# Optimization experiments

Measured on AMD Instinct MI355X. Metric: run time of the kernel, lower is better.

Reference implementation:

```python
import math
import jax, jax.numpy as jnp
from jax import lax


D_MODEL = 1024
BATCH = 8
SEQ = 4096
DEPTH = 1
DEC_BATCH = 2
DEC_SEQ = 8192

HEAD_DIM = 64
N_ATTN_HEADS = 8
ATTN_WIDTH = N_ATTN_HEADS * HEAD_DIM
ROT_DIM = HEAD_DIM // 4
ROPE_THETA = 500000.0
DILATED_PATTERNS = ((128, 1), (512, 4), (2048, 16))
N_SSM_HEADS = 8
SSM_HEAD_DIM = 64
SSM_WIDTH = N_SSM_HEADS * SSM_HEAD_DIM
SSM_GROUPS = 2
D_STATE = 128
CONV_K = 5
CHUNK = 128
CONV_CH = SSM_WIDTH + 2 * SSM_GROUPS * D_STATE
MIX_WIDTH = ATTN_WIDTH + SSM_WIDTH
IN_SIZES = (ATTN_WIDTH, ATTN_WIDTH, ATTN_WIDTH, SSM_WIDTH, SSM_WIDTH,
            SSM_GROUPS * D_STATE, SSM_GROUPS * D_STATE, N_SSM_HEADS, N_SSM_HEADS)
IN_WIDTH = 3 * ATTN_WIDTH + 2 * SSM_WIDTH + 2 * SSM_GROUPS * D_STATE + 2 * N_SSM_HEADS
N_EXPERTS = 16
CAPACITY_FACTOR = 2
D_FF_EXPERT = 2816
ALPHA = (2.0 * DEPTH) ** 0.25
BETA = (8.0 * DEPTH) ** -0.25
LN_EPS = 1e-5
RMS_EPS = 1e-5


def layer_norm(x, g, b):
    xf = x.astype(jnp.float32)
    mu = jnp.mean(xf, axis=-1, keepdims=True)
    var = jnp.mean(jnp.square(xf - mu), axis=-1, keepdims=True)
    return ((xf - mu) * lax.rsqrt(var + LN_EPS) * g.astype(jnp.float32) + b.astype(jnp.float32)).astype(x.dtype)


def partial_rotary(t, pos):
    half = ROT_DIM // 2
    inv = ROPE_THETA ** (-jnp.arange(half, dtype=jnp.float32) * 2.0 / ROT_DIM)
    ang = pos.astype(jnp.float32)[:, None] * inv[None, :]
    cos = jnp.cos(ang)[None, :, None, :].astype(t.dtype)
    sin = jnp.sin(ang)[None, :, None, :].astype(t.dtype)
    t1 = t[..., :half]
    t2 = t[..., half:ROT_DIM]
    return jnp.concatenate([t1 * cos - t2 * sin, t2 * cos + t1 * sin, t[..., ROT_DIM:]], axis=-1)


def dilated_window_attention(q, k, v, window, dil):
    b, s, h, e = q.shape
    half = window // (2 * dil)
    L = s // dil
    nb = -(-L // half)
    Lp = nb * half

    def to_sub(t):
        t = t.reshape(b, L, dil, h, e).transpose(0, 2, 1, 3, 4)
        t = jnp.pad(t, ((0, 0), (0, 0), (0, Lp - L), (0, 0), (0, 0)))
        return t.reshape(b, dil, nb, half, h, e)

    def band(t):
        tp = jnp.pad(t, ((0, 0), (0, 0), (1, 1), (0, 0), (0, 0), (0, 0)))
        return jnp.concatenate([tp[:, :, :-2], tp[:, :, 1:-1], tp[:, :, 2:]], axis=3)

    qs = to_sub(q)
    kb = band(to_sub(k))
    vb = band(to_sub(v))
    qpos = jnp.arange(nb)[:, None] * half + jnp.arange(half)[None, :]
    kpos = (jnp.arange(nb)[:, None] - 1) * half + jnp.arange(3 * half)[None, :]
    mask = ((jnp.abs(qpos[:, :, None] - kpos[:, None, :]) <= half)
            & (kpos[:, None, :] >= 0) & (kpos[:, None, :] < L))
    scores = jnp.einsum('bdnqhe,bdnkhe->bdnhqk', qs, kb,
                        preferred_element_type=jnp.float32) * (e ** -0.5)
    scores = jnp.where(mask[None, None, :, None], scores, -jnp.inf)
    lse = jax.nn.logsumexp(scores, axis=-1)
    p = jnp.exp(scores - lse[..., None])
    o = jnp.einsum('bdnhqk,bdnkhe->bdnqhe', p, vb.astype(jnp.float32))
    o = o.reshape(b, dil, Lp, h, e)[:, :, :L].transpose(0, 2, 1, 3, 4).reshape(b, s, h, e)
    lse = lse.transpose(0, 1, 2, 4, 3).reshape(b, dil, Lp, h)[:, :, :L]
    lse = lse.transpose(0, 2, 1, 3).reshape(b, s, h)
    return o, lse


def centred_dwconv(u, w, bias):
    out = lax.conv_general_dilated(u, w[:, None, :].astype(u.dtype), window_strides=(1,),
                                   padding=[(CONV_K // 2, CONV_K // 2)],
                                   dimension_numbers=('NWC', 'WIO', 'NWC'),
                                   feature_group_count=u.shape[-1])
    return out + bias.astype(u.dtype)


def ssd_scan(x, dt, A, Bm, Cm):
    b, s, h, p = x.shape
    g = Bm.shape[2]
    r = h // g
    n = Bm.shape[3]
    nc = s // CHUNK
    xc = x.astype(jnp.float32).reshape(b, nc, CHUNK, g, r, p)
    dtc = dt.reshape(b, nc, CHUNK, g, r)
    Bc = Bm.astype(jnp.float32).reshape(b, nc, CHUNK, g, n)
    Cc = Cm.astype(jnp.float32).reshape(b, nc, CHUNK, g, n)
    a_cs = jnp.cumsum(dtc * A.reshape(g, r), axis=2)
    xdt = xc * dtc[..., None]
    diff = a_cs[:, :, :, None] - a_cs[:, :, None, :]
    tri = jnp.tril(jnp.ones((CHUNK, CHUNK), dtype=bool))[:, :, None, None]
    Lm = jnp.exp(jnp.where(tri, diff, -jnp.inf))
    cb = jnp.einsum('bclgn,bcsgn->bclsg', Cc, Bc)
    y_diag = jnp.einsum('bclsgr,bcsgrp->bclgrp', cb[..., None] * Lm, xdt)
    decay_to_end = jnp.exp(a_cs[:, :, -1:] - a_cs)
    states = jnp.einsum('bclgn,bclgr,bclgrp->bcgrpn', Bc, decay_to_end, xdt)
    chunk_decay = jnp.exp(a_cs[:, :, -1])

    def step(prev, inp):
        st, dec = inp
        return prev * dec[..., None, None] + st, prev

    init = jnp.zeros((b, g, r, p, n), jnp.float32)
    _, prev_states = lax.scan(step, init, (states.swapaxes(0, 1), chunk_decay.swapaxes(0, 1)))
    prev_states = prev_states.swapaxes(0, 1)
    y_off = jnp.einsum('bclgn,bcgrpn,bclgr->bclgrp', Cc, prev_states, jnp.exp(a_cs))
    return (y_diag + y_off).reshape(b, s, h, p)


def hybrid_mixer(x, w_in, conv_w, conv_b, dt_bias, a_log, d_skip, ssm_norm_w, w_out):
    b, s, _ = x.shape
    proj = x @ w_in
    cuts = []
    acc = 0
    for sz in IN_SIZES[:-1]:
        acc += sz
        cuts.append(acc)
    q, k, v, z, xs, Bs, Cs, dtf, dtb = jnp.split(proj, cuts, axis=-1)

    pos = jnp.arange(s)
    q = partial_rotary(q.reshape(b, s, N_ATTN_HEADS, HEAD_DIM), pos)
    k = partial_rotary(k.reshape(b, s, N_ATTN_HEADS, HEAD_DIM), pos)
    v = v.reshape(b, s, N_ATTN_HEADS, HEAD_DIM)
    outs = []
    lses = []
    for window, dil in DILATED_PATTERNS:
        o_i, l_i = dilated_window_attention(q, k, v, window, dil)
        outs.append(o_i)
        lses.append(l_i)
    wts = jax.nn.softmax(jnp.stack(lses, axis=0), axis=0)
    attn = jnp.sum(wts[..., None] * jnp.stack(outs, axis=0), axis=0)
    attn = attn.reshape(b, s, ATTN_WIDTH).astype(x.dtype)

    xBC = jax.nn.silu(centred_dwconv(jnp.concatenate([xs, Bs, Cs], axis=-1), conv_w, conv_b))
    xs, Bs, Cs = jnp.split(xBC, [SSM_WIDTH, SSM_WIDTH + SSM_GROUPS * D_STATE], axis=-1)
    xh = xs.reshape(b, s, N_SSM_HEADS, SSM_HEAD_DIM)
    Bg = Bs.reshape(b, s, SSM_GROUPS, D_STATE)
    Cg = Cs.reshape(b, s, SSM_GROUPS, D_STATE)
    dtb32 = dt_bias.astype(jnp.float32)
    dt_f = jax.nn.softplus(dtf.astype(jnp.float32) + dtb32[0])
    dt_b = jax.nn.softplus(dtb.astype(jnp.float32) + dtb32[1])
    A = -jnp.exp(a_log.astype(jnp.float32))
    rev = lambda t: jnp.flip(t, axis=1)
    y_f = ssd_scan(xh, dt_f, A[0], Bg, Cg)
    y_b = rev(ssd_scan(rev(xh), rev(dt_b), A[1], rev(Bg), rev(Cg)))
    y = y_f + y_b + d_skip.astype(jnp.float32)[:, None] * xh.astype(jnp.float32)
    y = y.reshape(b, s, SSM_WIDTH) * jax.nn.silu(z.astype(jnp.float32))
    y = y * lax.rsqrt(jnp.mean(jnp.square(y), axis=-1, keepdims=True) + RMS_EPS) * ssm_norm_w.astype(jnp.float32)

    return jnp.concatenate([attn, y.astype(x.dtype)], axis=-1) @ w_out


def expert_choice_ffn(x, w_router, w_gate, w_up, w_down):
    b, s, d = x.shape
    T = b * s
    cap = CAPACITY_FACTOR * T // N_EXPERTS
    h = x.reshape(T, d)
    aff = jax.nn.softmax((h @ w_router).astype(jnp.float32), axis=-1)
    gate_vals, tok_idx = lax.top_k(aff.T, cap)
    xg = h[tok_idx]
    hid = jax.nn.silu(jnp.einsum('ecd,edf->ecf', xg, w_gate)) * jnp.einsum('ecd,edf->ecf', xg, w_up)
    out = jnp.einsum('ecf,efd->ecd', hid, w_down) * gate_vals[..., None].astype(x.dtype)
    y = jnp.zeros_like(h).at[tok_idx.reshape(-1)].add(out.reshape(-1, d))
    return y.reshape(b, s, d)


def setup_inputs(seed: int = 0) -> dict:
    key = jax.random.key(seed)
    ks = jax.random.split(key, 20)
    f32 = jnp.float32
    x_prompt = jax.random.normal(ks[0], (BATCH, SEQ, D_MODEL), f32)
    x_sample = jax.random.normal(ks[1], (DEC_BATCH, DEC_SEQ, D_MODEL), f32)
    w_in = jax.random.normal(ks[2], (DEPTH, D_MODEL, IN_WIDTH), f32) * D_MODEL ** -0.5
    conv_w = jax.random.normal(ks[3], (DEPTH, CONV_K, CONV_CH), f32) * CONV_K ** -0.5
    conv_b = 0.02 * jax.random.normal(ks[4], (DEPTH, CONV_CH), f32)
    u = jax.random.uniform(ks[5], (DEPTH, 2, N_SSM_HEADS), f32)
    dt0 = jnp.exp(u * (math.log(0.1) - math.log(1e-3)) + math.log(1e-3))
    dt_bias = dt0 + jnp.log(-jnp.expm1(-dt0))
    a_log = jnp.log(jax.random.uniform(ks[6], (DEPTH, 2, N_SSM_HEADS), f32, minval=1.0, maxval=16.0))
    d_skip = 1.0 + 0.1 * jax.random.normal(ks[7], (DEPTH, N_SSM_HEADS), f32)
    ssm_norm_w = 1.0 + 0.1 * jax.random.normal(ks[8], (DEPTH, SSM_WIDTH), f32)
    w_out = jax.random.normal(ks[9], (DEPTH, MIX_WIDTH, D_MODEL), f32) * (MIX_WIDTH ** -0.5) * BETA
    ln1_g = 1.0 + 0.1 * jax.random.normal(ks[10], (DEPTH, D_MODEL), f32)
    ln1_b = 0.02 * jax.random.normal(ks[11], (DEPTH, D_MODEL), f32)
    w_router = jax.random.normal(ks[12], (DEPTH, D_MODEL, N_EXPERTS), f32) * D_MODEL ** -0.5
    w_gate = jax.random.normal(ks[13], (DEPTH, N_EXPERTS, D_MODEL, D_FF_EXPERT), f32) * D_MODEL ** -0.5
    w_up = jax.random.normal(ks[14], (DEPTH, N_EXPERTS, D_MODEL, D_FF_EXPERT), f32) * D_MODEL ** -0.5
    w_down = jax.random.normal(ks[15], (DEPTH, N_EXPERTS, D_FF_EXPERT, D_MODEL), f32) * (D_FF_EXPERT ** -0.5) * BETA
    ln2_g = 1.0 + 0.1 * jax.random.normal(ks[16], (DEPTH, D_MODEL), f32)
    ln2_b = 0.02 * jax.random.normal(ks[17], (DEPTH, D_MODEL), f32)
    return {'x_prompt': x_prompt, 'x_sample': x_sample, 'w_in': w_in, 'conv_w': conv_w,
            'conv_b': conv_b, 'dt_bias': dt_bias, 'a_log': a_log, 'd_skip': d_skip,
            'ssm_norm_w': ssm_norm_w, 'w_out': w_out, 'ln1_g': ln1_g, 'ln1_b': ln1_b,
            'w_router': w_router, 'w_gate': w_gate, 'w_up': w_up, 'w_down': w_down,
            'ln2_g': ln2_g, 'ln2_b': ln2_b}


def reference(x_prompt, x_sample, w_in, conv_w, conv_b, dt_bias, a_log, d_skip, ssm_norm_w,
              w_out, ln1_g, ln1_b, w_router, w_gate, w_up, w_down, ln2_g, ln2_b):
    def trunk(x):
        for l in range(DEPTH):
            mix = hybrid_mixer(x, w_in[l], conv_w[l], conv_b[l], dt_bias[l], a_log[l],
                               d_skip[l], ssm_norm_w[l], w_out[l])
            x = layer_norm(ALPHA * x + mix, ln1_g[l], ln1_b[l])
            ffn = expert_choice_ffn(x, w_router[l], w_gate[l], w_up[l], w_down[l])
            x = layer_norm(ALPHA * x + ffn, ln2_g[l], ln2_b[l])
        return x

    y_prompt = trunk(x_prompt)
    y_sample = trunk(x_sample)
    return (y_prompt, y_sample)
```

## Files before the change

kernel.hip:

```cpp
#include <hip/hip_runtime.h>
#include <hip/hip_cooperative_groups.h>
#include <cstdio>
#include <cstdint>
namespace cg = cooperative_groups;

#define DI __device__ __forceinline__
#define LAS __attribute__((address_space(3)))
typedef unsigned short bf16_t;
typedef short bf16x8 __attribute__((ext_vector_type(8)));
typedef short s16x4 __attribute__((ext_vector_type(4)));
typedef float f32x4 __attribute__((ext_vector_type(4)));
typedef unsigned u32x4 __attribute__((ext_vector_type(4)));
typedef unsigned u32x2 __attribute__((ext_vector_type(2)));
typedef int i32x4 __attribute__((ext_vector_type(4)));
typedef int i32x8 __attribute__((ext_vector_type(8)));

constexpr int TT = 49152;
constexpr int TP = 32768;
constexpr int DM = 1024;
constexpr int INW = 3088;
constexpr int FF = 2816;
constexpr int NE = 16;
constexpr int SLOTS_E = 6144;
constexpr float ALPHA = 1.189207115002721f;
constexpr float LN_EPS = 1e-5f, RMS_EPS = 1e-5f;

constexpr size_t MiB = 1u << 20;
constexpr size_t TILE_ELEMS = (size_t)TT * 256;
constexpr size_t TILE_BYTES = TILE_ELEMS * 2;
constexpr size_t WS_WI = 0;
constexpr size_t WS_WO = 6 * MiB;
constexpr size_t WS_DT = 8 * MiB;
constexpr size_t WS_ROPE = 11 * MiB;
constexpr size_t WS_AFF = 12 * MiB;
constexpr size_t WS_IDX = 15 * MiB;
constexpr size_t WS_GATE = 15 * MiB + 512 * 1024;
constexpr size_t WS_P = 20 * MiB;
constexpr size_t WS_XC = 308 * MiB;
constexpr size_t WS_XB = 404 * MiB;
constexpr size_t WS_MIX = WS_XB;
constexpr size_t WS_YF = WS_P + 8 * TILE_BYTES;
constexpr size_t WS_YB = WS_P + 10 * TILE_BYTES;
constexpr size_t WS_INV = 16 * MiB;
constexpr size_t WS_WD = 20 * MiB;
constexpr size_t WS_WGU = 108 * MiB;
constexpr size_t WS_EO = 212 * MiB;
constexpr size_t WS_X1B = 308 * MiB;
constexpr size_t WS_HID = 404 * MiB;
constexpr size_t WS_END = 668 * MiB;

constexpr int LDS_BYTES = 147456;
constexpr int NTHR = 512;

DI unsigned f2bf(float f) { unsigned u = __float_as_uint(f); return (u + 0x7fffu + ((u >> 16) & 1u)) >> 16; }
typedef float f32x2v __attribute__((ext_vector_type(2)));
typedef __bf16 bf16x2v __attribute__((ext_vector_type(2)));
DI unsigned pk2(float lo, float hi) { const f32x2v f = {lo, hi}; return __builtin_bit_cast(unsigned, __builtin_convertvector(f, bf16x2v)); }
DI unsigned pk4_f8(float a, float b, float c, float d) { int w = 0; w = __builtin_amdgcn_cvt_pk_fp8_f32(a, b, w, false); w = __builtin_amdgcn_cvt_pk_fp8_f32(c, d, w, true); return (unsigned)w; }
DI i32x8 cat8(bf16x8 lo, bf16x8 hi) { const i32x4 a = __builtin_bit_cast(i32x4, lo), b = __builtin_bit_cast(i32x4, hi); return __builtin_shufflevector(a, b, 0, 1, 2, 3, 4, 5, 6, 7); }
constexpr float WGU_SCALE = 32.0f, WD_SCALE = 64.0f;
DI float bflo(unsigned u) { return __uint_as_float(u << 16); }
DI float bfhi(unsigned u) { return __uint_as_float(u & 0xffff0000u); }
DI float wave_sum(float v) {
#pragma unroll
    for (int o = 1; o < 64; o <<= 1) v += __shfl_xor(v, o);
    return v;
}
DI void st_tr8_pair(LAS bf16_t* base, int stride, int colpair, int lane, const u32x4 v) {
    const unsigned px = __shfl_xor(v.x, 1), py = __shfl_xor(v.y, 1), pz = __shfl_xor(v.z, 1), pw = __shfl_xor(v.w, 1);
    const bool odd = (lane & 1) != 0;
    const unsigned d0 = odd ? ((px >> 16) | (v.x & 0xffff0000u)) : ((v.x & 0xffffu) | (px << 16));
    const unsigned d1 = odd ? ((py >> 16) | (v.y & 0xffff0000u)) : ((v.y & 0xffffu) | (py << 16));
    const unsigned d2 = odd ? ((pz >> 16) | (v.z & 0xffff0000u)) : ((v.z & 0xffffu) | (pz << 16));
    const unsigned d3 = odd ? ((pw >> 16) | (v.w & 0xffff0000u)) : ((v.w & 0xffffu) | (pw << 16));
    LAS unsigned* wp = (LAS unsigned*)(base + (odd ? stride : 0)) + colpair;
    wp[0] = d0; wp[stride] = d1; wp[2 * stride] = d2; wp[3 * stride] = d3;
}
DI float silu_f(float x) { return x * __builtin_amdgcn_rcpf(1.0f + __expf(-x)); }
#define LDS_WAIT() asm volatile("s_waitcnt lgkmcnt(0)" ::: "memory")

struct Params { const float* in[18]; float* out; unsigned char* ws; };
DI int lane_id() { int l = (int)__builtin_amdgcn_mbcnt_hi(~0u, __builtin_amdgcn_mbcnt_lo(~0u, 0u)); asm volatile("" : "+v"(l)); return l; }
#define TIDX(wave_) ((wave_) * 64 + lane_id())

DI const float* xrow_ptr(const Params& p, int t) { return t < TP ? p.in[0] + (size_t)t * DM : p.in[1] + (size_t)(t - TP) * DM; }

namespace pg8 {
constexpr int BM = 256, BK = 64, HALF = 128, HTB = HALF * BK * 2, NXCD = 8, WGM = 8;
DI int lds_byte(int r, int c) { const int st = (r >> 4) * 2 + (c >> 5), rr = r & 15, cc = c & 31, ob = rr * 64 + cc * 2; return st * 1024 + (ob ^ (((ob >> 9) & 1) << 5)); }
DI void stage_rc(int b, int& R, int& C) { const int st = b / 1024, sb = b % 1024, swz = sb ^ (((sb >> 9) & 1) << 5); R = (st >> 1) * 16 + swz / 64; C = (st & 1) * 32 + (swz % 64) / 2; }
DI int perm32(int rho) { const int n = rho >> 4, i = rho & 15; return 8 * (i >> 2) + 4 * n + (i & 3); }

struct Unit { int pm, pn, bt; };

DI int xcd_remap(int L, int nwg) { const int q = nwg / NXCD, r = nwg % NXCD, xcd = L % NXCD, off = L / NXCD; return (xcd < r ? xcd * (q + 1) : r * (q + 1) + (xcd - r) * q) + off; }

struct SchedPlain {
    int nM, nN, nwg, G, c;
    DI void init(int M, int N, int G_, int c_) { nM = M / BM; nN = N / BM; nwg = nM * nN; G = G_; c = c_; }
    DI bool next(int i, Unit& u) const {
        const int L = i * G + c; if (L >= nwg) return false;
        const int wgid = xcd_remap(L, nwg);
        const int nig = WGM * nN, gid = wgid / nig, fm = gid * WGM, gsz = (nM - fm) < WGM ? (nM - fm) : WGM;
        u.pm = fm + ((wgid % nig) % gsz); u.pn = (wgid % nig) / gsz; u.bt = u.pn; return true;
    }
    DI int arow(const Unit& u, int r) const { return u.pm * BM + r; }
};
template <int NPN, bool GATHER> struct SchedGrouped {
    int G, c; const int* idx;
    DI bool next(int i, Unit& u) const {
        constexpr int PER_E = 24 * NPN, NWG = NE * PER_E;
        const int L = i * G + c; if (L >= NWG) return false;
        const int wgid = xcd_remap(L, NWG);
        const int e = wgid / PER_E, rem = wgid % PER_E;
        const int gid = rem / (8 * NPN), w2 = rem % (8 * NPN);
        u.pm = e * 24 + gid * 8 + (w2 % 8); u.pn = w2 / 8; u.bt = e * NPN + u.pn; return true;
    }
    DI int arow(const Unit& u, int r) const { if (GATHER) return idx[u.pm * BM + r]; else return u.pm * BM + r; }
};

template <class Epi, class Sched, bool F8 = false>
DI void gemm_phase(LAS unsigned char* lds, const bf16_t* Ag, const bf16_t* Btg, const int K, const Sched& S, const Epi& E, const int wave_in) {
    const int tid = TIDX(wave_in), wid = wave_in, lane = tid & 63, wr = wid >> 2, wc = wid & 3, fr = lane & 15, fq = lane >> 4;
    const int nt = K / BK;
    unsigned voffB[2];
#pragma unroll
    for (int i = 0; i < 2; ++i) { int R, C; stage_rc(tid * 16 + i * 8192, R, C); const int Rb = Epi::PERM ? ((R & ~31) + perm32(R & 31)) : R;
        voffB[i] = (unsigned)(Rb * K + C) * 2u; }
    const unsigned rowbytes = (unsigned)K * 2u;
    const size_t kstep = (size_t)(BK * 2);
    const size_t hstep = (size_t)HALF * K * 2;
    const size_t tstep = 2 * hstep;
    const unsigned ldsw = (unsigned)wid * 1024u;
    const int aoff = lds_byte(wr * 64 + fr, fq * 8), boff = lds_byte(wc * 32 + fr, fq * 8);
#define PG8_SA(b, h) (((b) * 2 + (h)) * HTB)
#define PG8_SB(b, h) ((4 + (b) * 2 + (h)) * HTB)
#define PG8_STAGE(bufoff, gbase, voff) do { _Pragma("unroll") for (int _i = 0; _i < 2; ++_i) \
        __builtin_amdgcn_global_load_lds((const unsigned*)((const char*)(gbase) + (voff)[_i]), (LAS unsigned*)(lds + (bufoff) + ldsw + _i * 8192), 16, 0, 0); } while (0)
#define PG8_STAGEA(bufoff, o0, o1, kb) do { \
        __builtin_amdgcn_global_load_lds((const unsigned*)((const char*)Ag + (size_t)(o0) + (size_t)(kb)), (LAS unsigned*)(lds + (bufoff) + ldsw), 16, 0, 0); \
        __builtin_amdgcn_global_load_lds((const unsigned*)((const char*)Ag + (size_t)(o1) + (size_t)(kb)), (LAS unsigned*)(lds + (bufoff) + ldsw + 8192), 16, 0, 0); } while (0)
#define PG8_LDA(dst, b, h) do { _Pragma("unroll") for (int m = 0; m < 4; ++m) _Pragma("unroll") for (int k = 0; k < 2; ++k) dst[m][k] = *(const LAS bf16x8*)(lds + PG8_SA(b, h) + aoff + m * 2048 + k * 1024); } while (0)
#define PG8_LDB(dst, b, h) do { _Pragma("unroll") for (int n = 0; n < 2; ++n) _Pragma("unroll") for (int k = 0; k < 2; ++k) dst[n][k] = *(const LAS bf16x8*)(lds + PG8_SB(b, h) + boff + n * 2048 + k * 1024); } while (0)
#define PG8_MMA(ai, bj, At, Bt) do { __builtin_amdgcn_s_setprio(1); _Pragma("unroll") for (int m = 0; m < 4; ++m) _Pragma("unroll") for (int n = 0; n < 2; ++n) { \
        if constexpr (F8) { acc[ai][bj][m][n] = __builtin_amdgcn_mfma_scale_f32_16x16x128_f8f6f4(cat8(Bt[n][0], Bt[n][1]), cat8(At[m][0], At[m][1]), acc[ai][bj][m][n], 0, 0, 0, 0, 0, 0); } \
        else { _Pragma("unroll") for (int k = 0; k < 2; ++k) acc[ai][bj][m][n] = __builtin_amdgcn_mfma_f32_16x16x32_bf16(Bt[n][k], At[m][k], acc[ai][bj][m][n], 0, 0, 0); } } \
        __builtin_amdgcn_s_setprio(0); } while (0)
#define PG8_WAIT_V(n) asm volatile("s_waitcnt vmcnt(" #n ")" ::: "memory")
#define PG8_WAIT_L(n) asm volatile("s_waitcnt lgkmcnt(" #n ")" ::: "memory")
#define PG8_BAR __builtin_amdgcn_s_barrier()
#define PG8_SCHED __builtin_amdgcn_sched_barrier(0)
#define PG8_OFFS(u, o00, o01, o10, o11) do { int R0_, C0_, R1_, C1_; const int t2_ = TIDX(wid); stage_rc(t2_ * 16, R0_, C0_); stage_rc(t2_ * 16 + 8192, R1_, C1_); \
        o00 = (unsigned)S.arow(u, R0_) * rowbytes + (unsigned)C0_ * 2u; o01 = (unsigned)S.arow(u, R1_) * rowbytes + (unsigned)C1_ * 2u; \
        o10 = (unsigned)S.arow(u, HALF + R0_) * rowbytes + (unsigned)C0_ * 2u; o11 = (unsigned)S.arow(u, HALF + R1_) * rowbytes + (unsigned)C1_ * 2u; } while (0)
    Unit cur, nxt; int ui = 0;
    if (!S.next(0, cur)) return;
    f32x4 acc[2][2][4][2];
#pragma unroll
    for (int a = 0; a < 2; ++a)
#pragma unroll
        for (int b = 0; b < 2; ++b)
#pragma unroll
            for (int m = 0; m < 4; ++m)
#pragma unroll
                for (int n = 0; n < 2; ++n) acc[a][b][m][n] = (f32x4){0.f, 0.f, 0.f, 0.f};
    bf16x8 At[4][2], B0[2][2], B1[2][2];
    unsigned c00, c01, c10, c11;
    PG8_OFFS(cur, c00, c01, c10, c11);
    const char* cB = (const char*)Btg + (size_t)cur.bt * tstep;
    PG8_STAGE(PG8_SB(0, 0), cB, voffB); PG8_STAGE(PG8_SB(0, 1), cB + hstep, voffB); PG8_STAGEA(PG8_SA(0, 0), c00, c01, 0); PG8_STAGEA(PG8_SA(0, 1), c10, c11, 0);
    if (wr == 1) PG8_BAR;
    PG8_WAIT_V(2); PG8_BAR;
    PG8_STAGE(PG8_SB(1, 0), cB + kstep, voffB); PG8_STAGEA(PG8_SA(1, 0), c00, c01, kstep); PG8_STAGE(PG8_SB(1, 1), cB + hstep + kstep, voffB);
    PG8_WAIT_V(6); PG8_BAR;
    for (;;) {
        const bool has_next = S.next(ui + 1, nxt);
        const char* nB = has_next ? (const char*)Btg + (size_t)nxt.bt * tstep : cB;
        for (int t = 0; t < nt; t += 2) {
            const bool last = (t == nt - 2);
            const size_t kb1 = (size_t)(t + 1) * kstep;
            const size_t kb2 = last ? 0 : (size_t)(t + 2) * kstep, kb3 = kb2 + kstep;
            const char* b2 = last ? nB : cB + (size_t)(t + 2) * kstep; const char* b3 = b2 + kstep;
            PG8_LDB(B0, 0, 0); PG8_LDB(B1, 0, 1); PG8_SCHED; PG8_LDA(At, 0, 0); PG8_STAGEA(PG8_SA(1, 1), c10, c11, kb1);
            PG8_WAIT_V(8); PG8_WAIT_L(0); PG8_BAR; PG8_MMA(0, 0, At, B0); PG8_MMA(0, 1, At, B1); PG8_BAR; PG8_SCHED;
            if (last && has_next) { PG8_OFFS(nxt, c00, c01, c10, c11); }
            PG8_LDA(At, 0, 1); PG8_STAGE(PG8_SB(0, 0), b2, voffB); PG8_STAGE(PG8_SB(0, 1), b2 + hstep, voffB); PG8_STAGEA(PG8_SA(0, 0), c00, c01, kb2);
            PG8_WAIT_V(8); PG8_WAIT_L(0); PG8_BAR; PG8_MMA(1, 0, At, B0); PG8_MMA(1, 1, At, B1); PG8_BAR; PG8_SCHED;
            PG8_LDB(B0, 1, 0); PG8_LDB(B1, 1, 1); PG8_SCHED; PG8_LDA(At, 1, 0); PG8_STAGEA(PG8_SA(0, 1), c10, c11, kb2);
            PG8_WAIT_V(8); PG8_WAIT_L(0); PG8_BAR; PG8_MMA(0, 0, At, B0); PG8_MMA(0, 1, At, B1); PG8_BAR; PG8_SCHED;
            PG8_LDA(At, 1, 1); PG8_STAGE(PG8_SB(1, 0), b3, voffB); PG8_STAGE(PG8_SB(1, 1), b3 + hstep, voffB); PG8_STAGEA(PG8_SA(1, 0), c00, c01, kb3);
            PG8_WAIT_V(8); PG8_WAIT_L(0); PG8_BAR; PG8_MMA(1, 0, At, B0); PG8_MMA(1, 1, At, B1); PG8_BAR; PG8_SCHED;
        }
        if (wr == 0) PG8_BAR;
        { const int l2 = lane_id(); E(acc, cur, wr, wc, l2 & 15, l2 >> 4); }
        if (!has_next) break;
#pragma unroll
        for (int a = 0; a < 2; ++a)
#pragma unroll
            for (int b = 0; b < 2; ++b)
#pragma unroll
                for (int m = 0; m < 4; ++m)
#pragma unroll
                    for (int n = 0; n < 2; ++n) acc[a][b][m][n] = (f32x4){0.f, 0.f, 0.f, 0.f};
        cur = nxt; cB = nB; ++ui;
        if (wr == 1) PG8_BAR;
    }
    PG8_WAIT_V(0);
    PG8_BAR;
#undef PG8_SA
#undef PG8_SB
#undef PG8_STAGE
#undef PG8_STAGEA
#undef PG8_LDA
#undef PG8_LDB
#undef PG8_MMA
#undef PG8_WAIT_V
#undef PG8_WAIT_L
#undef PG8_BAR
#undef PG8_SCHED
#undef PG8_OFFS
}

struct EpiProj {
    static constexpr bool PERM = true;
    bf16_t* P; const float* rope;
    DI void operator()(const f32x4 (&acc)[2][2][4][2], const Unit& u, int wr, int wc, int fr, int fq) const {
        bf16_t* base = P + (size_t)u.pn * TILE_ELEMS;
        const bool rot = (u.pn < 4) && ((wc & 1) == 0);
#pragma unroll
        for (int ai = 0; ai < 2; ++ai)
#pragma unroll
            for (int m = 0; m < 4; ++m) {
                const int row = u.pm * BM + ai * HALF + wr * 64 + m * 16 + fr;
                asm volatile("" ::: "memory");
                f32x4 cs0 = {1.f, 1.f, 1.f, 1.f}, cs1 = cs0, sn0 = {0.f, 0.f, 0.f, 0.f}, sn1 = sn0;
                if (rot && fq < 2) {
                    const int s = row < TP ? (row & 4095) : (row & 8191);
                    const f32x4* rp = (const f32x4*)(rope + (size_t)s * 16);
                    cs0 = rp[0]; cs1 = rp[1]; sn0 = rp[2]; sn1 = rp[3];
                    if (fq == 0) { sn0 = -sn0; sn1 = -sn1; }
                }
#pragma unroll
                for (int bj = 0; bj < 2; ++bj) {
                    f32x4 v0 = acc[ai][bj][m][0], v1 = acc[ai][bj][m][1];
                    if (rot) {
                        f32x4 o0, o1;
#pragma unroll
                        for (int j = 0; j < 4; ++j) { o0[j] = __shfl_xor(v0[j], 16); o1[j] = __shfl_xor(v1[j], 16); }
                        if (fq < 2) { v0 = v0 * cs0 + o0 * sn0; v1 = v1 * cs1 + o1 * sn1; }
                    }
                    u32x4 w; w.x = pk2(v0[0], v0[1]); w.y = pk2(v0[2], v0[3]); w.z = pk2(v1[0], v1[1]); w.w = pk2(v1[2], v1[3]);
                    *(u32x4*)(base + (size_t)row * 256 + bj * HALF + wc * 32 + 8 * fq) = w;
                }
            }
    }
};
struct EpiOut {
    static constexpr bool PERM = false;
    Params p;
    DI void operator()(const f32x4 (&acc)[2][2][4][2], const Unit& u, int wr, int wc, int fr, int fq) const {
#pragma unroll
        for (int ai = 0; ai < 2; ++ai)
#pragma unroll
            for (int m = 0; m < 4; ++m) {
                const int row = u.pm * BM + ai * HALF + wr * 64 + m * 16 + fr;
                const float* xr = xrow_ptr(p, row); float* orow = p.out + (size_t)row * DM;
#pragma unroll
                for (int bj = 0; bj < 2; ++bj)
#pragma unroll
                    for (int n = 0; n < 2; ++n) {
                        const int col = u.pn * BM + bj * HALF + wc * 32 + 16 * n + 4 * fq;
                        const f32x4 xv = *(const f32x4*)(xr + col);
                        *(f32x4*)(orow + col) = xv * ALPHA + acc[ai][bj][m][n];
                    }
            }
    }
};
struct EpiGU {
    static constexpr bool PERM = true;
    unsigned char* H;
    DI void operator()(const f32x4 (&acc)[2][2][4][2], const Unit& u, int wr, int wc, int fr, int fq) const {
#pragma unroll
        for (int ai = 0; ai < 2; ++ai)
#pragma unroll
            for (int m = 0; m < 4; ++m) {
                const int row = u.pm * BM + ai * HALF + wr * 64 + m * 16 + fr;
                const f32x4 g0 = acc[ai][0][m][0], g1 = acc[ai][0][m][1], u0 = acc[ai][1][m][0], u1 = acc[ai][1][m][1];
                f32x4 h0, h1;
#pragma unroll
                for (int j = 0; j < 4; ++j) { h0[j] = silu_f(g0[j] * (1.0f / WGU_SCALE)) * (u0[j] * (1.0f / WGU_SCALE)); h1[j] = silu_f(g1[j] * (1.0f / WGU_SCALE)) * (u1[j] * (1.0f / WGU_SCALE)); }
                u32x2 w; w.x = pk4_f8(h0[0], h0[1], h0[2], h0[3]); w.y = pk4_f8(h1[0], h1[1], h1[2], h1[3]);
                *(u32x2*)(H + (size_t)row * FF + u.pn * 128 + wc * 32 + 8 * fq) = w;
            }
    }
};
struct EpiDown {
    static constexpr bool PERM = true;
    bf16_t* eo; const float* gate;
    DI void operator()(const f32x4 (&acc)[2][2][4][2], const Unit& u, int wr, int wc, int fr, int fq) const {
#pragma unroll
        for (int ai = 0; ai < 2; ++ai)
#pragma unroll
            for (int m = 0; m < 4; ++m) {
                const int slot = u.pm * BM + ai * HALF + wr * 64 + m * 16 + fr;
                const float gv = gate[slot] * (1.0f / WD_SCALE);
                bf16_t* orow = eo + (size_t)slot * DM + u.pn * BM + wc * 32 + 8 * fq;
#pragma unroll
                for (int bj = 0; bj < 2; ++bj) {
                    const f32x4 v0 = acc[ai][bj][m][0] * gv, v1 = acc[ai][bj][m][1] * gv;
                    u32x4 w; w.x = pk2(v0[0], v0[1]); w.y = pk2(v0[2], v0[3]); w.z = pk2(v1[0], v1[1]); w.w = pk2(v1[2], v1[3]);
                    *(u32x4*)(orow + bj * HALF) = w;
                }
            }
    }
};
}

DI void transpose_item(const float* W, int ldw, int k0, int n0, bf16_t* WT, int ldt, int drow0, LAS float* scr, int lane) {
#pragma unroll 8
    for (int i = 0; i < 32; ++i) { const int kk = 2 * i + (lane >> 5); scr[kk * 33 + (lane & 31)] = W[(size_t)(k0 + kk) * ldw + n0 + (lane & 31)]; }
    LDS_WAIT();
    const int c = lane & 7;
#pragma unroll
    for (int j = 0; j < 4; ++j) { const int n = (lane >> 3) + 8 * j; const LAS float* s = scr + (8 * c) * 33 + n;
        u32x4 o; o.x = pk2(s[0 * 33], s[1 * 33]); o.y = pk2(s[2 * 33], s[3 * 33]); o.z = pk2(s[4 * 33], s[5 * 33]); o.w = pk2(s[6 * 33], s[7 * 33]);
        *(u32x4*)(WT + (size_t)(drow0 + n) * ldt + k0 + 8 * c) = o; }
    LDS_WAIT();
}

DI void transpose_item_f8(const float* W, int ldw, int k0, int n0, unsigned char* WT, int ldt, int drow0, float scale, LAS float* scr, int lane) {
#pragma unroll 8
    for (int i = 0; i < 32; ++i) { const int kk = 2 * i + (lane >> 5); scr[kk * 33 + (lane & 31)] = W[(size_t)(k0 + kk) * ldw + n0 + (lane & 31)] * scale; }
    LDS_WAIT();
    const int c = lane & 7;
#pragma unroll
    for (int j = 0; j < 4; ++j) { const int n = (lane >> 3) + 8 * j; const LAS float* sp = scr + (8 * c) * 33 + n;
        u32x2 o; o.x = pk4_f8(sp[0 * 33], sp[1 * 33], sp[2 * 33], sp[3 * 33]); o.y = pk4_f8(sp[4 * 33], sp[5 * 33], sp[6 * 33], sp[7 * 33]);
        *(u32x2*)(WT + (size_t)(drow0 + n) * ldt + k0 + 8 * c) = o; }
    LDS_WAIT();
}

DI void sincos_small(double r, double& s, double& c) {
    const double r2 = r * r; double ss = 1.0, cc = 1.0;
#pragma unroll
    for (int n = 12; n >= 1; --n) { ss = 1.0 - ss * r2 * (1.0 / (double)((2 * n) * (2 * n + 1))); cc = 1.0 - cc * r2 * (1.0 / (double)((2 * n - 1) * (2 * n))); }
    s = r * ss; c = cc;
}

DI void dot16(const f32x4 (&v)[4], const LAS float* wT, int lane, float (&r)[16]) {
#pragma unroll
    for (int e = 0; e < 16; ++e) {
        float a = 0.f;
        if ((e & 1) == 0) asm volatile("" ::: "memory");
#pragma unroll
        for (int j = 0; j < 4; ++j) { const f32x4 w = *(const LAS f32x4*)(wT + e * 1024 + 256 * j + 4 * lane); a += v[j][0] * w[0] + v[j][1] * w[1] + v[j][2] * w[2] + v[j][3] * w[3]; }
        r[e] = wave_sum(a);
    }
}

DI void phase0(const Params& p, LAS unsigned char* lds, int gw, int NGW, int wave, int lane) {
    const int tid = TIDX(wave);
    {
        LAS float* scr = (LAS float*)(lds + wave * 16384);
        for (int it = gw; it < 2048; it += NGW) {
            if (it < 1536) { const int kb = it / 96, nb = it % 96; transpose_item(p.in[2], INW, 64 * kb, 32 * nb, (bf16_t*)(p.ws + WS_WI), DM, 32 * nb, scr, lane); }
            else { const int r = it - 1536, kb = r / 32, nb = r % 32; transpose_item(p.in[9], DM, 64 * kb, 32 * nb, (bf16_t*)(p.ws + WS_WO), DM, 32 * nb, scr, lane); }
        }
    }
    {
        float* rope = (float*)(p.ws + WS_ROPE);
        const float invf[8] = {1.0f, 0.1939227432012558f, 0.03760603070259094f, 0.007292664609849453f, 0.0014142135623842478f, 0.00027424818836152554f, 5.318296098266728e-05f, 1.0313386155758053e-05f};
        for (int id = blockIdx.x * NTHR + tid; id < 8192 * 8; id += gridDim.x * NTHR) {
            const int pos = id >> 3, i = id & 7;
            float inv = invf[0];
#pragma unroll
            for (int k = 1; k < 8; ++k) inv = (i == k) ? invf[k] : inv;
            const float ang = (float)pos * inv;
            const double x = (double)ang; const double kq = rint(x * 0.15915494309189535); const double r = x - kq * 6.283185307179586476925;
            double s, c; sincos_small(r, s, c);
            rope[pos * 16 + i] = (float)c; rope[pos * 16 + 8 + i] = (float)s;
        }
    }
    __syncthreads();
    LAS float* wT = (LAS float*)lds;
    for (int id = tid; id < 16384; id += NTHR) { const int k = id >> 4, e = id & 15; wT[e * 1024 + k] = p.in[2][(size_t)k * INW + 3072 + e]; }
    __syncthreads();
    const float* dtb = p.in[5];
    float bias = 0.f;
    if (lane < 16) bias = dtb[lane];
    bf16_t* xb = (bf16_t*)(p.ws + WS_XB); float* dtout = (float*)(p.ws + WS_DT);
    for (int t = gw; t < TT; t += NGW) {
        const f32x4* xr = (const f32x4*)xrow_ptr(p, t) + lane;
        f32x4 v[4];
#pragma unroll
        for (int j = 0; j < 4; ++j) v[j] = xr[64 * j];
        u32x2* o8 = (u32x2*)(xb + (size_t)t * DM) + lane;
#pragma unroll
        for (int j = 0; j < 4; ++j) { u32x2 w; w.x = pk2(v[j][0], v[j][1]); w.y = pk2(v[j][2], v[j][3]); o8[64 * j] = w; }
        float r[16]; dot16(v, wT, lane, r);
        float mine = 0.f;
#pragma unroll
        for (int e = 0; e < 16; ++e) mine = (lane == e) ? r[e] : mine;
        if (lane < 16) { const float z = mine + bias; dtout[(size_t)t * 16 + lane] = fmaxf(z, 0.f) + log1pf(__expf(-fabsf(z))); }
    }
}

DI void conv_phase(const Params& p, int wave) {
    const int tid = blockIdx.x * NTHR + TIDX(wave), nthr = gridDim.x * NTHR;
    const int c = tid & 127, ch = 8 * c, tile = ch >> 8, cit = ch & 255;
    const float* cw = p.in[3]; const float* cb = p.in[4];
    float w[5][8], b[8];
#pragma unroll
    for (int j = 0; j < 5; ++j)
#pragma unroll
        for (int e = 0; e < 8; ++e) w[j][e] = cw[j * 1024 + ch + e];
#pragma unroll
    for (int e = 0; e < 8; ++e) b[e] = cb[ch + e];
    const bf16_t* src = (const bf16_t*)(p.ws + WS_P) + (size_t)(8 + tile) * TILE_ELEMS + cit;
    bf16_t* dst = (bf16_t*)(p.ws + WS_XC) + (size_t)tile * TILE_ELEMS + cit;
    for (int it = tid; it < TT * 128; it += nthr) {
        const int t = it >> 7;
        const int S = t < TP ? 4096 : 8192, s = t & (S - 1);
        float a[8];
#pragma unroll
        for (int e = 0; e < 8; ++e) a[e] = b[e];
#pragma unroll
        for (int j = 0; j < 5; ++j) {
            const int sj = s + j - 2;
            if (sj >= 0 && sj < S) {
                const u32x4 v = *(const u32x4*)(src + (size_t)(t + j - 2) * 256);
                a[0] += bflo(v.x) * w[j][0]; a[1] += bfhi(v.x) * w[j][1]; a[2] += bflo(v.y) * w[j][2]; a[3] += bfhi(v.y) * w[j][3];
                a[4] += bflo(v.z) * w[j][4]; a[5] += bfhi(v.z) * w[j][5]; a[6] += bflo(v.w) * w[j][6]; a[7] += bfhi(v.w) * w[j][7];
            }
        }
        u32x4 o; o.x = pk2(silu_f(a[0]), silu_f(a[1])); o.y = pk2(silu_f(a[2]), silu_f(a[3])); o.z = pk2(silu_f(a[4]), silu_f(a[5])); o.w = pk2(silu_f(a[6]), silu_f(a[7]));
        *(u32x4*)(dst + (size_t)t * 256) = o;
    }
}

DI bf16x8 tr_pair(const LAS bf16_t* lo, const LAS bf16_t* hi) {
    const s16x4 a = __builtin_amdgcn_ds_read_tr16_b64_v4i16((LAS s16x4*)lo), b = __builtin_amdgcn_ds_read_tr16_b64_v4i16((LAS s16x4*)hi);
    return __builtin_shufflevector(a, b, 0, 1, 2, 3, 4, 5, 6, 7);
}
DI void attn_step_params(int sidx, int p0, int& d, int& base, int& nk, int& kbase, bool& actA, bool& actB) {
    const int pi = sidx < 12 ? 0 : (sidx < 18 ? 1 : 2);
    const int st = sidx - (pi == 0 ? 0 : (pi == 1 ? 12 : (sidx < 23 ? 18 : 23)));
    d = 1 << (2 * pi); base = p0 - 64 * d + (sidx >= 23 ? 8 : 0); nk = pi == 0 ? 377 : (pi == 1 ? 191 : 144); kbase = 32 * st;
    actA = sidx < 23; actB = sidx < 18 || sidx >= 23;
}
DI void attn_phase(const Params& p, LAS unsigned char* lds, int gw, int NGW, int wave, int lane) {
    LAS bf16_t* Vn0 = (LAS bf16_t*)(lds + wave * 9216);
    const bf16_t* Pb = (const bf16_t*)(p.ws + WS_P);
    bf16_t* mix = (bf16_t*)(p.ws + WS_MIX);
    const int c = lane & 15, q = lane >> 4, qp = (lane & 15) >> 2, pp = lane & 3;
    for (int wi = gw; wi < 12288; wi += NGW) {
        const int head = wi & 7, qg = wi >> 3;
        const int t0 = (qg >> 3) * 256 + (qg & 7);
        const int S = t0 < TP ? 4096 : 8192, sbase = t0 & ~(S - 1), p0 = t0 - sbase;
        const int hoff = (head & 3) * 64;
        const bf16_t* Qt = Pb + (size_t)(0 + (head >> 2)) * TILE_ELEMS + hoff;
        const bf16_t* Kt = Pb + (size_t)(2 + (head >> 2)) * TILE_ELEMS + hoff;
        const bf16_t* Vg = Pb + (size_t)(4 + (head >> 2)) * TILE_ELEMS + hoff;
        bf16x8 qf[2][2];
#pragma unroll
        for (int X = 0; X < 2; ++X) { const bf16_t* qrow = Qt + (size_t)(t0 + 8 * X + 16 * c) * 256;
#pragma unroll
            for (int ks = 0; ks < 2; ++ks) {
                const u32x4 w = *(const u32x4*)(qrow + 32 * ks + 8 * q); constexpr float QS = 0.125f * 1.4426950408889634f;
                u32x4 o; o.x = pk2(bflo(w.x) * QS, bfhi(w.x) * QS); o.y = pk2(bflo(w.y) * QS, bfhi(w.y) * QS); o.z = pk2(bflo(w.z) * QS, bfhi(w.z) * QS); o.w = pk2(bflo(w.w) * QS, bfhi(w.w) * QS);
                qf[X][ks] = __builtin_bit_cast(bf16x8, o); } }
        f32x4 O[2][4];
#pragma unroll
        for (int X = 0; X < 2; ++X)
#pragma unroll
            for (int d4 = 0; d4 < 4; ++d4) O[X][d4] = (f32x4){0.f, 0.f, 0.f, 0.f};
        float mrun[2] = {-1e30f, -1e30f}, lsum[2] = {0.f, 0.f};
        u32x4 vb[3][4]; bf16x8 kb[3][2][2];
#define ATT_LOADS(sidx_, V_, K_) do { int d_, base_, nk_, kbase_; bool a_, b_; attn_step_params(sidx_, p0, d_, base_, nk_, kbase_, a_, b_); \
            _Pragma("unroll") for (int i = 0; i < 4; ++i) { const int id = lane + 64 * i, key = id >> 3, dc = id & 7; \
                int pos = base_ + d_ * (kbase_ + key); pos = pos < 0 ? 0 : (pos > S - 1 ? S - 1 : pos); \
                V_[i] = *(const u32x4*)(Vg + (size_t)(sbase + pos) * 256 + 8 * dc); } \
            _Pragma("unroll") for (int kt = 0; kt < 2; ++kt) { int pos = base_ + d_ * (kbase_ + 16 * kt + c); pos = pos < 0 ? 0 : (pos > S - 1 ? S - 1 : pos); \
                const bf16_t* krow = Kt + (size_t)(sbase + pos) * 256; K_[kt][0] = *(const bf16x8*)(krow + 8 * q); K_[kt][1] = *(const bf16x8*)(krow + 32 + 8 * q); } } while (0)
        ATT_LOADS(0, vb[0], kb[0]);
        ATT_LOADS(1, vb[1], kb[1]);
#pragma unroll
        for (int i = 0; i < 4; ++i) { const int id = lane + 64 * i; *(LAS u32x4*)(Vn0 + (id >> 3) * 72 + 8 * (id & 7)) = vb[0][i]; }
        for (int s3 = 0; s3 < 30; s3 += 3) {
#pragma unroll
          for (int u = 0; u < 3; ++u) {
            const int sidx = s3 + u;
            if (sidx + 2 < 28) ATT_LOADS(sidx + 2, vb[(u + 2) % 3], kb[(u + 2) % 3]);
            if (sidx < 28) {
            int d, base, nk, kbase; bool act[2]; attn_step_params(sidx, p0, d, base, nk, kbase, act[0], act[1]);
            const int win = 64 * d;
            bf16x8 vf[4];
            { const LAS bf16_t* Vn = Vn0 + (sidx & 1) * 2304;
#pragma unroll
              for (int d4 = 0; d4 < 4; ++d4) { const LAS bf16_t* vr = Vn + (4 * q + qp) * 72 + 16 * d4 + 4 * pp; vf[d4] = tr_pair(vr, vr + 16 * 72); } }
            if (sidx + 1 < 28) { LAS bf16_t* Vw = Vn0 + ((sidx + 1) & 1) * 2304;
#pragma unroll
              for (int i = 0; i < 4; ++i) { const int id = lane + 64 * i; *(LAS u32x4*)(Vw + (id >> 3) * 72 + 8 * (id & 7)) = vb[(u + 1) % 3][i]; } }
            f32x4 sc[2][2];
#pragma unroll
            for (int X = 0; X < 2; ++X)
#pragma unroll
                for (int kt = 0; kt < 2; ++kt) {
                    f32x4 a = {0.f, 0.f, 0.f, 0.f};
                    a = __builtin_amdgcn_mfma_f32_16x16x32_bf16(kb[u][kt][0], qf[X][0], a, 0, 0, 0);
                    a = __builtin_amdgcn_mfma_f32_16x16x32_bf16(kb[u][kt][1], qf[X][1], a, 0, 0, 0);
                    sc[X][kt] = a;
                }
            const int sh = d == 1 ? 0 : (d == 4 ? 2 : 4);
            int rr[2]; unsigned rng[2];
#pragma unroll
            for (int X = 0; X < 2; ++X) {
                const int pq = p0 + 8 * X + 16 * c;
                const int nb = base < 0 ? -base : 0;
                int klo = (pq - win - base) >> sh; const int k2 = (nb + d - 1) >> sh; klo = klo > k2 ? klo : k2;
                int khi = (pq + win - base) >> sh; const int k3 = (S - 1 - base) >> sh; khi = khi < k3 ? khi : k3; khi = khi < nk - 1 ? khi : nk - 1;
                if (!act[X]) { klo = 1 << 20; khi = klo; }
                rr[X] = kbase + 4 * q - klo; rng[X] = (unsigned)(khi - klo);
            }
            bool valid[2][2][4]; float mloc[2];
#pragma unroll
            for (int X = 0; X < 2; ++X) {
                float m = -1e30f;
#pragma unroll
                for (int kt = 0; kt < 2; ++kt)
#pragma unroll
                    for (int j = 0; j < 4; ++j) {
                        valid[X][kt][j] = (unsigned)(rr[X] + 16 * kt + j) <= rng[X];
                        const float sv = valid[X][kt][j] ? sc[X][kt][j] : -1e30f;
                        sc[X][kt][j] = sv; m = fmaxf(m, sv);
                    }
                mloc[X] = m;
            }
#pragma unroll
            for (int X = 0; X < 2; ++X) {
                const u32x2 r = __builtin_amdgcn_permlane32_swap(__float_as_uint(mloc[X]), __float_as_uint(mloc[X]), false, false);
                mloc[X] = fmaxf(fmaxf(mloc[X], __uint_as_float(r[0])), __uint_as_float(r[1]));
            }
#pragma unroll
            for (int X = 0; X < 2; ++X) {
                const u32x2 r = __builtin_amdgcn_permlane16_swap(__float_as_uint(mloc[X]), __float_as_uint(mloc[X]), false, false);
                mloc[X] = fmaxf(fmaxf(mloc[X], __uint_as_float(r[0])), __uint_as_float(r[1]));
            }
            float alpha[2]; bf16x8 pf[2];
#pragma unroll
            for (int X = 0; X < 2; ++X) {
                const float mnew = fmaxf(mrun[X], mloc[X]); alpha[X] = __builtin_amdgcn_exp2f(mrun[X] - mnew); mrun[X] = mnew;
                float ps = 0.f; float pv[2][4];
#pragma unroll
                for (int kt = 0; kt < 2; ++kt)
#pragma unroll
                    for (int j = 0; j < 4; ++j) { pv[kt][j] = valid[X][kt][j] ? __builtin_amdgcn_exp2f(sc[X][kt][j] - mnew) : 0.f; ps += pv[kt][j]; }
                lsum[X] = lsum[X] * alpha[X] + ps;
                u32x4 pw; pw.x = pk2(pv[0][0], pv[0][1]); pw.y = pk2(pv[0][2], pv[0][3]); pw.z = pk2(pv[1][0], pv[1][1]); pw.w = pk2(pv[1][2], pv[1][3]);
                pf[X] = __builtin_bit_cast(bf16x8, pw);
            }
#pragma unroll
            for (int d4 = 0; d4 < 4; ++d4)
#pragma unroll
                for (int X = 0; X < 2; ++X) O[X][d4] = __builtin_amdgcn_mfma_f32_16x16x32_bf16(vf[d4], pf[X], O[X][d4] * alpha[X], 0, 0, 0);
            }
          }
        }
#undef ATT_LOADS
#pragma unroll
        for (int X = 0; X < 2; ++X) {
            float l = lsum[X]; l += __shfl_xor(l, 16); l += __shfl_xor(l, 32);
            const float inv = 1.0f / l;
            bf16_t* orow = mix + (size_t)(t0 + 8 * X + 16 * c) * DM + head * 64 + 4 * q;
#pragma unroll
            for (int d4 = 0; d4 < 4; ++d4) { u32x2 w; w.x = pk2(O[X][d4][0] * inv, O[X][d4][1] * inv); w.y = pk2(O[X][d4][2] * inv, O[X][d4][3] * inv); *(u32x2*)(orow + 16 * d4) = w; }
        }
    }
}

constexpr size_t WS_SLOC = WS_P;
constexpr size_t WS_DEC = WS_P + 96 * MiB;
constexpr int N_SSD_ITEMS = 6144;
constexpr int N_SSD_UNITS = 3072;
struct SsdUnit { int h, g, tok0, itf, itb; float Af, Ab; };
DI SsdUnit ssd_decode(const Params& p, int u) {
    SsdUnit I; const int cg = u >> 3; I.h = u & 7; I.g = I.h >> 2; I.tok0 = cg * 128;
    int seq, cn, nc; if (cg < 256) { seq = cg >> 5; cn = cg & 31; nc = 32; } else { seq = 8 + ((cg - 256) >> 6); cn = (cg - 256) & 63; nc = 64; }
    const int wf = seq * 16 + I.h * 2, wb = wf + 1;
    I.itf = (wf < 128 ? 32 * wf : 4096 + 64 * (wf - 128)) + cn;
    I.itb = (wb < 128 ? 32 * wb : 4096 + 64 * (wb - 128)) + (nc - 1 - cn);
    I.Af = -__expf(p.in[6][I.h]); I.Ab = -__expf(p.in[6][8 + I.h]);
    return I;
}
DI void ssd_scan_chunk2(float f0, float f1, float b0, float b1, float Af, float Ab, LAS float* acsf, LAS float* acsb, LAS float* dtsf, LAS float* dtsb, int lane) {
    const float v0 = f0 * Af, v1 = f1 * Af; float ps = v0 + v1;
    const float w0 = b0 * Ab, w1 = b1 * Ab; float qs = w0 + w1;
#pragma unroll
    for (int o = 1; o < 64; o <<= 1) { const float t = __shfl_up(ps, o); const float t2 = __shfl_down(qs, o); if (lane >= o) ps += t; if (lane + o < 64) qs += t2; }
    acsf[2 * lane] = ps - v1; acsf[2 * lane + 1] = ps; acsb[2 * lane] = qs; acsb[2 * lane + 1] = qs - w0;
    dtsf[2 * lane] = f0; dtsf[2 * lane + 1] = f1; dtsb[2 * lane] = b0; dtsb[2 * lane + 1] = b1;
}
DI u32x4 scale8(const u32x4 v, float sc) { u32x4 o; o.x = pk2(bflo(v.x) * sc, bfhi(v.x) * sc); o.y = pk2(bflo(v.y) * sc, bfhi(v.y) * sc); o.z = pk2(bflo(v.z) * sc, bfhi(v.z) * sc); o.w = pk2(bflo(v.w) * sc, bfhi(v.w) * sc); return o; }
DI void ssd_state_phase(const Params& p, LAS unsigned char* lds, int wave, int lane) {
    const int tid = TIDX(wave), c = lane & 15, q = lane >> 4, w = wave, qp = (lane & 15) >> 2, pp = lane & 3;
    LAS float* acsf = (LAS float*)(lds + 0); LAS float* acsb = (LAS float*)(lds + 512); LAS float* dtsf = (LAS float*)(lds + 1024); LAS float* dtsb = (LAS float*)(lds + 1536);
    LAS bf16_t* Xf = (LAS bf16_t*)(lds + 2048); LAS bf16_t* Xb = (LAS bf16_t*)(lds + 2048 + 18432); LAS bf16_t* Bn = (LAS bf16_t*)(lds + 2048 + 2 * 18432);
    const float* dtb = (const float*)(p.ws + WS_DT);
    const bf16_t* XCb = (const bf16_t*)(p.ws + WS_XC);
    bf16_t* Sl = (bf16_t*)(p.ws + WS_SLOC); float* decv = (float*)(p.ws + WS_DEC);
    int it = (gridDim.x % 8 == 0) ? ((int)blockIdx.x % 8) * ((int)gridDim.x / 8) + (int)blockIdx.x / 8 : (int)blockIdx.x;
    if (it >= N_SSD_UNITS) return;
    SsdUnit I = ssd_decode(p, it);
    float pf0 = 0.f, pf1 = 0.f, pb0 = 0.f, pb1 = 0.f; u32x4 xv[2], bv[4];
#define SSD_LOADS_A(I) do { \
        if (w == 0) { const float* d_ = dtb + (size_t)((I).tok0 + 2 * lane) * 16 + (I).h; pf0 = d_[0]; pb0 = d_[8]; pf1 = d_[16]; pb1 = d_[24]; } \
        _Pragma("unroll") for (int i = 0; i < 2; ++i) { const int id = tid + NTHR * i, l = id >> 3, pc = id & 7; \
            xv[i] = *(const u32x4*)(XCb + (size_t)((I).h >> 2) * TILE_ELEMS + (size_t)((I).tok0 + l) * 256 + ((I).h & 3) * 64 + 8 * pc); } \
        _Pragma("unroll") for (int i = 0; i < 4; ++i) { const int id = tid + NTHR * i, l = id >> 4, ncn = id & 15; \
            bv[i] = *(const u32x4*)(XCb + 2 * TILE_ELEMS + (size_t)((I).tok0 + l) * 256 + (I).g * 128 + 8 * ncn); } } while (0)
    SSD_LOADS_A(I);
    for (; it < N_SSD_UNITS; it += gridDim.x) {
        if (w == 0) ssd_scan_chunk2(pf0, pf1, pb0, pb1, I.Af, I.Ab, acsf, acsb, dtsf, dtsb, lane);
        __syncthreads();
        const float aendf = acsf[127], aendb = acsb[0];
#pragma unroll
        for (int i = 0; i < 2; ++i) {
            const int id = tid + NTHR * i, l = id >> 3, pc = id & 7;
            *(LAS u32x4*)(Xf + l * 72 + 8 * pc) = scale8(xv[i], dtsf[l] * __expf(aendf - acsf[l]));
            *(LAS u32x4*)(Xb + l * 72 + 8 * pc) = scale8(xv[i], dtsb[l] * __expf(aendb - acsb[l]));
        }
#pragma unroll
        for (int i = 0; i < 4; ++i) { const int id = tid + NTHR * i; *(LAS u32x4*)(Bn + (id >> 4) * 136 + 8 * (id & 15)) = bv[i]; }
        const int itf = I.itf, itb = I.itb;
        const int itn = it + gridDim.x;
        if (itn < N_SSD_UNITS) { I = ssd_decode(p, itn); SSD_LOADS_A(I); }
        __syncthreads();
        bf16_t* sof = Sl + (size_t)itf * 8192 + 16 * w + 4 * q; bf16_t* sob = Sl + (size_t)itb * 8192 + 16 * w + 4 * q;
#pragma unroll
        for (int pt = 0; pt < 4; ++pt) {
            f32x4 af = {0.f, 0.f, 0.f, 0.f}, ab = {0.f, 0.f, 0.f, 0.f};
#pragma unroll
            for (int ks = 0; ks < 4; ++ks) {
                const LAS bf16_t* br = Bn + (32 * ks + 8 * q + qp) * 136 + 16 * w + 4 * pp;
                const LAS bf16_t* xrf = Xf + (32 * ks + 8 * q + qp) * 72 + 16 * pt + 4 * pp;
                const LAS bf16_t* xrb = Xb + (32 * ks + 8 * q + qp) * 72 + 16 * pt + 4 * pp;
                const bf16x8 bfr = tr_pair(br, br + 4 * 136);
                af = __builtin_amdgcn_mfma_f32_16x16x32_bf16(bfr, tr_pair(xrf, xrf + 4 * 72), af, 0, 0, 0);
                ab = __builtin_amdgcn_mfma_f32_16x16x32_bf16(bfr, tr_pair(xrb, xrb + 4 * 72), ab, 0, 0, 0);
            }
            u32x2 o; o.x = pk2(af[0], af[1]); o.y = pk2(af[2], af[3]); *(u32x2*)(sof + (16 * pt + c) * 128) = o;
            o.x = pk2(ab[0], ab[1]); o.y = pk2(ab[2], ab[3]); *(u32x2*)(sob + (16 * pt + c) * 128) = o;
        }
        if (tid == 0) { decv[itf] = __expf(aendf); decv[itb] = __expf(aendb); }
    }
#undef SSD_LOADS_A
}
DI void ssd_scan_phase(const Params& p, int wave) {
    unsigned* Sl = (unsigned*)(p.ws + WS_SLOC); const float* decv = (const float*)(p.ws + WS_DEC);
    for (int chain = blockIdx.x * NTHR + TIDX(wave); chain < 160 * 4096; chain += gridDim.x * NTHR) {
        const int w = chain >> 12, j = chain & 4095;
        const int nc = w < 128 ? 32 : 64, cb = w < 128 ? 32 * w : 4096 + 64 * (w - 128);
        unsigned* ptr = Sl + (size_t)cb * 4096 + j; const float* dp = decv + cb;
        float s0 = 0.f, s1 = 0.f;
        for (int c0 = 0; c0 < nc; c0 += 8) {
            unsigned v[8]; float d[8];
#pragma unroll
            for (int k = 0; k < 8; ++k) { v[k] = ptr[(size_t)(c0 + k) * 4096]; d[k] = dp[c0 + k]; }
#pragma unroll
            for (int k = 0; k < 8; ++k) { ptr[(size_t)(c0 + k) * 4096] = pk2(s0, s1); s0 = s0 * d[k] + bflo(v[k]); s1 = s1 * d[k] + bfhi(v[k]); }
        }
    }
}
constexpr int SSDC_XF = 4096, SSDC_XB = SSDC_XF + 18432, SSDC_BN = SSDC_XB + 18432, SSDC_SF = SSDC_BN + 128 * 272, SSDC_SB = SSDC_SF + 64 * 272, SSDC_END = SSDC_SB + 64 * 272;
static_assert(SSDC_END <= 131072, "ssd lds");
DI void ssd_out_phase(const Params& p, LAS unsigned char* lds, int wave, int lane) {
    const int tid = TIDX(wave), c = lane & 15, q = lane >> 4, w = wave, qp = (lane & 15) >> 2, pp = lane & 3;
    LAS bf16_t* Xf = (LAS bf16_t*)(lds + SSDC_XF); LAS bf16_t* Xb = (LAS bf16_t*)(lds + SSDC_XB); LAS bf16_t* Bn = (LAS bf16_t*)(lds + SSDC_BN);
    LAS bf16_t* Sf = (LAS bf16_t*)(lds + SSDC_SF); LAS bf16_t* Sb = (LAS bf16_t*)(lds + SSDC_SB);
    const float* dtb = (const float*)(p.ws + WS_DT);
    const bf16_t* XCb = (const bf16_t*)(p.ws + WS_XC);
    const bf16_t* Sl = (const bf16_t*)(p.ws + WS_SLOC);
    int it = (gridDim.x % 8 == 0) ? ((int)blockIdx.x % 8) * ((int)gridDim.x / 8) + (int)blockIdx.x / 8 : (int)blockIdx.x;
    if (it >= N_SSD_UNITS) return;
    SsdUnit I = ssd_decode(p, it);
    float pf0 = 0.f, pf1 = 0.f, pb0 = 0.f, pb1 = 0.f; u32x4 xv[2], bv[4], svf[2], svb[2]; bf16x8 Cn[4];
#define SSD_LOADS_C(I) do { \
        if (w == 0) { const float* d_ = dtb + (size_t)((I).tok0 + 2 * lane) * 16 + (I).h; pf0 = d_[0]; pb0 = d_[8]; pf1 = d_[16]; pb1 = d_[24]; } \
        _Pragma("unroll") for (int i = 0; i < 2; ++i) { const int id = tid + NTHR * i, l = id >> 3, pc = id & 7; \
            xv[i] = *(const u32x4*)(XCb + (size_t)((I).h >> 2) * TILE_ELEMS + (size_t)((I).tok0 + l) * 256 + ((I).h & 3) * 64 + 8 * pc); \
            svf[i] = *(const u32x4*)(Sl + (size_t)(I).itf * 8192 + (size_t)id * 8); svb[i] = *(const u32x4*)(Sl + (size_t)(I).itb * 8192 + (size_t)id * 8); } \
        _Pragma("unroll") for (int i = 0; i < 4; ++i) { const int id = tid + NTHR * i, l = id >> 4, ncn = id & 15; \
            bv[i] = *(const u32x4*)(XCb + 2 * TILE_ELEMS + (size_t)((I).tok0 + l) * 256 + (I).g * 128 + 8 * ncn); } \
        { const bf16_t* cr = XCb + 3 * TILE_ELEMS + (size_t)((I).tok0 + 16 * w + c) * 256 + (I).g * 128 + 8 * q; \
          _Pragma("unroll") for (int ks = 0; ks < 4; ++ks) Cn[ks] = *(const bf16x8*)(cr + 32 * ks); } } while (0)
    SSD_LOADS_C(I);
    int par = 0;
    for (; it < N_SSD_UNITS; it += gridDim.x, par ^= 1) {
        LAS float* acsf = (LAS float*)(lds + par * 2048); LAS float* acsb = acsf + 128; LAS float* dtsf = acsf + 256; LAS float* dtsb = acsf + 384;
        if (w == 0) ssd_scan_chunk2(pf0, pf1, pb0, pb1, I.Af, I.Ab, acsf, acsb, dtsf, dtsb, lane);
        __syncthreads();
#pragma unroll
        for (int i = 0; i < 2; ++i) {
            const int id = tid + NTHR * i, l = id >> 3, pc = id & 7;
            *(LAS u32x4*)(Xf + l * 72 + 8 * pc) = scale8(xv[i], dtsf[l]);
            *(LAS u32x4*)(Xb + l * 72 + 8 * pc) = scale8(xv[i], dtsb[l]);
            *(LAS u32x4*)(Sf + (id >> 4) * 136 + 8 * (id & 15)) = svf[i];
            *(LAS u32x4*)(Sb + (id >> 4) * 136 + 8 * (id & 15)) = svb[i];
        }
#pragma unroll
        for (int i = 0; i < 4; ++i) { const int id = tid + NTHR * i; *(LAS u32x4*)(Bn + (id >> 4) * 136 + 8 * (id & 15)) = bv[i]; }
        bf16x8 Cf[4];
#pragma unroll
        for (int ks = 0; ks < 4; ++ks) Cf[ks] = Cn[ks];
        const int tok0 = I.tok0, hh = I.h;
        const int itn = it + gridDim.x;
        if (itn < N_SSD_UNITS) { I = ssd_decode(p, itn); SSD_LOADS_C(I); }
        __syncthreads();
        {
            const int l = 16 * w + c;
            const float alf = acsf[l], alb = acsb[l];
            f32x4 accf[4], accb[4];
#pragma unroll
            for (int pt = 0; pt < 4; ++pt) {
                f32x4 a = {0.f, 0.f, 0.f, 0.f}, b = {0.f, 0.f, 0.f, 0.f};
#pragma unroll
                for (int ks = 0; ks < 4; ++ks) {
                    a = __builtin_amdgcn_mfma_f32_16x16x32_bf16(*(const LAS bf16x8*)(Sf + (16 * pt + c) * 136 + 32 * ks + 8 * q), Cf[ks], a, 0, 0, 0);
                    b = __builtin_amdgcn_mfma_f32_16x16x32_bf16(*(const LAS bf16x8*)(Sb + (16 * pt + c) * 136 + 32 * ks + 8 * q), Cf[ks], b, 0, 0, 0);
                }
                accf[pt] = a * __expf(alf); accb[pt] = b * __expf(alb);
            }
            const int spd = w >> 1;
            for (int sp = 0; sp < 4; ++sp) {
                f32x4 Mf[2], Mb[2];
#pragma unroll
                for (int hx = 0; hx < 2; ++hx) {
                    const int st = 2 * sp + hx;
                    f32x4 G = {0.f, 0.f, 0.f, 0.f};
#pragma unroll
                    for (int ks = 0; ks < 4; ++ks) G = __builtin_amdgcn_mfma_f32_16x16x32_bf16(*(const LAS bf16x8*)(Bn + (16 * st + c) * 136 + 32 * ks + 8 * q), Cf[ks], G, 0, 0, 0);
#pragma unroll
                    for (int j = 0; j < 4; ++j) {
                        const int sx = 16 * st + 4 * q + j;
                        Mf[hx][j] = (sx <= l) ? G[j] * __expf(alf - acsf[sx]) : 0.f;
                        Mb[hx][j] = (sx >= l) ? G[j] * __expf(alb - acsb[sx]) : 0.f;
                    }
                }
                if (sp <= spd) {
                    u32x4 pw; pw.x = pk2(Mf[0][0], Mf[0][1]); pw.y = pk2(Mf[0][2], Mf[0][3]); pw.z = pk2(Mf[1][0], Mf[1][1]); pw.w = pk2(Mf[1][2], Mf[1][3]);
                    const bf16x8 pf = __builtin_bit_cast(bf16x8, pw);
#pragma unroll
                    for (int pt = 0; pt < 4; ++pt) { const LAS bf16_t* xr = Xf + (32 * sp + 4 * q + qp) * 72 + 16 * pt + 4 * pp;
                        accf[pt] = __builtin_amdgcn_mfma_f32_16x16x32_bf16(tr_pair(xr, xr + 16 * 72), pf, accf[pt], 0, 0, 0); }
                }
                if (sp >= spd) {
                    u32x4 pw; pw.x = pk2(Mb[0][0], Mb[0][1]); pw.y = pk2(Mb[0][2], Mb[0][3]); pw.z = pk2(Mb[1][0], Mb[1][1]); pw.w = pk2(Mb[1][2], Mb[1][3]);
                    const bf16x8 pf = __builtin_bit_cast(bf16x8, pw);
#pragma unroll
                    for (int pt = 0; pt < 4; ++pt) { const LAS bf16_t* xr = Xb + (32 * sp + 4 * q + qp) * 72 + 16 * pt + 4 * pp;
                        accb[pt] = __builtin_amdgcn_mfma_f32_16x16x32_bf16(tr_pair(xr, xr + 16 * 72), pf, accb[pt], 0, 0, 0); }
                }
            }
            bf16_t* yrf = (bf16_t*)(p.ws + WS_YF) + hh * 64 + (size_t)(tok0 + l) * 512 + 4 * q;
            bf16_t* yrb = (bf16_t*)(p.ws + WS_YB) + hh * 64 + (size_t)(tok0 + l) * 512 + 4 * q;
#pragma unroll
            for (int pt = 0; pt < 4; ++pt) {
                u32x2 o; o.x = pk2(accf[pt][0], accf[pt][1]); o.y = pk2(accf[pt][2], accf[pt][3]); *(u32x2*)(yrf + 16 * pt) = o;
                o.x = pk2(accb[pt][0], accb[pt][1]); o.y = pk2(accb[pt][2], accb[pt][3]); *(u32x2*)(yrb + 16 * pt) = o;
            }
        }
    }
#undef SSD_LOADS_C
}

DI void gate_phase(const Params& p, int gw, int NGW, int lane) {
    const bf16_t* yf = (const bf16_t*)(p.ws + WS_YF); const bf16_t* yb = (const bf16_t*)(p.ws + WS_YB);
    const bf16_t* xh = (const bf16_t*)(p.ws + WS_XC) + (size_t)(lane >> 5) * TILE_ELEMS + (8 * lane & 255);
    const bf16_t* zt = (const bf16_t*)(p.ws + WS_P) + (size_t)(6 + (lane >> 5)) * TILE_ELEMS + (8 * lane & 255);
    bf16_t* mix = (bf16_t*)(p.ws + WS_MIX) + 512 + 8 * lane;
    const float D = p.in[7][lane >> 3];
    float nw[8];
#pragma unroll
    for (int e = 0; e < 8; ++e) nw[e] = p.in[8][8 * lane + e];
    for (int t = gw; t < TT; t += NGW) {
        const u32x4 a = *(const u32x4*)(yf + (size_t)t * 512 + 8 * lane), b = *(const u32x4*)(yb + (size_t)t * 512 + 8 * lane);
        const u32x4 x = *(const u32x4*)(xh + (size_t)t * 256), z = *(const u32x4*)(zt + (size_t)t * 256);
        float y[8];
        y[0] = (bflo(a.x) + bflo(b.x) + D * bflo(x.x)) * silu_f(bflo(z.x)); y[1] = (bfhi(a.x) + bfhi(b.x) + D * bfhi(x.x)) * silu_f(bfhi(z.x));
        y[2] = (bflo(a.y) + bflo(b.y) + D * bflo(x.y)) * silu_f(bflo(z.y)); y[3] = (bfhi(a.y) + bfhi(b.y) + D * bfhi(x.y)) * silu_f(bfhi(z.y));
        y[4] = (bflo(a.z) + bflo(b.z) + D * bflo(x.z)) * silu_f(bflo(z.z)); y[5] = (bfhi(a.z) + bfhi(b.z) + D * bfhi(x.z)) * silu_f(bfhi(z.z));
        y[6] = (bflo(a.w) + bflo(b.w) + D * bflo(x.w)) * silu_f(bflo(z.w)); y[7] = (bfhi(a.w) + bfhi(b.w) + D * bfhi(x.w)) * silu_f(bfhi(z.w));
        float ss = 0.f;
#pragma unroll
        for (int e = 0; e < 8; ++e) ss += y[e] * y[e];
        ss = wave_sum(ss);
        const float r = 1.0f / sqrtf(ss * (1.0f / 512.0f) + RMS_EPS);
        u32x4 o; o.x = pk2(y[0] * r * nw[0], y[1] * r * nw[1]); o.y = pk2(y[2] * r * nw[2], y[3] * r * nw[3]); o.z = pk2(y[4] * r * nw[4], y[5] * r * nw[5]); o.w = pk2(y[6] * r * nw[6], y[7] * r * nw[7]);
        *(u32x4*)(mix + (size_t)t * DM) = o;
    }
}

DI void expert_gu_weights_phase(const Params& p, LAS unsigned char* lds, int gw, int NGW, int wave, int lane) {
    LAS float* scr = (LAS float*)(lds + wave * 16384);
    for (int it = gw; it < 16 * 2816; it += NGW) {
        const int e = it / 2816, r = it % 2816;
        const int isup = r >= 1408, rr = isup ? r - 1408 : r, kb = rr / 88, nb = rr % 88, n0 = 32 * nb;
        const float* W = (isup ? p.in[14] : p.in[13]) + (size_t)e * DM * FF;
        transpose_item_f8(W, FF, 64 * kb, n0, p.ws + WS_WGU, DM, e * 5632 + 256 * (n0 >> 7) + (n0 & 127) + (isup ? 128 : 0), WGU_SCALE, scr, lane);
    }
}
DI void expert_down_weights(const Params& p, LAS unsigned char* lds, int vw, int NVW, int wave, int lane) {
    LAS float* scr = (LAS float*)(lds + 4096 + wave * 16384);
    for (int it = vw; it < 16 * 1408; it += NVW) {
        const int e = it / 1408, rr = it % 1408, kb = rr / 32, nb = rr % 32;
        transpose_item_f8(p.in[15] + (size_t)e * FF * DM, DM, 64 * kb, 32 * nb, p.ws + WS_WD, FF, e * 1024 + 32 * nb, WD_SCALE, scr, lane);
    }
}

DI void ln1_router_phase(const Params& p, LAS unsigned char* lds, int gw, int NGW, int wave, int lane) {
    const int tid = TIDX(wave);
    LAS float* wT = (LAS float*)lds;
    for (int id = tid; id < 16384; id += NTHR) { const int k = id >> 4, e = id & 15; wT[e * 1024 + k] = p.in[12][id]; }
    __syncthreads();
    f32x4 gg[4], bb[4];
#pragma unroll
    for (int j = 0; j < 4; ++j) { gg[j] = ((const f32x4*)p.in[10])[64 * j + lane]; bb[j] = ((const f32x4*)p.in[11])[64 * j + lane]; }
    unsigned char* x1b = p.ws + WS_X1B; float* aff = (float*)(p.ws + WS_AFF);
    for (int t = gw; t < TT; t += NGW) {
        f32x4* orow = (f32x4*)(p.out + (size_t)t * DM) + lane;
        f32x4 v[4]; float s = 0.f;
#pragma unroll
        for (int j = 0; j < 4; ++j) { v[j] = orow[64 * j]; s += (v[j][0] + v[j][1]) + (v[j][2] + v[j][3]); }
        const float mean = wave_sum(s) * (1.0f / DM); float s2 = 0.f;
#pragma unroll
        for (int j = 0; j < 4; ++j) { v[j] = v[j] - mean; s2 += (v[j][0] * v[j][0] + v[j][1] * v[j][1]) + (v[j][2] * v[j][2] + v[j][3] * v[j][3]); }
        const float rstd = 1.0f / sqrtf(wave_sum(s2) * (1.0f / DM) + LN_EPS);
        unsigned* o4 = (unsigned*)(x1b + (size_t)t * DM) + lane;
#pragma unroll
        for (int j = 0; j < 4; ++j) {
            v[j] = v[j] * rstd * gg[j] + bb[j];
            orow[64 * j] = v[j] * ALPHA;
            o4[64 * j] = pk4_f8(v[j][0], v[j][1], v[j][2], v[j][3]);
        }
        float r[16]; dot16(v, wT, lane, r);
        float mx = r[0];
#pragma unroll
        for (int e = 1; e < 16; ++e) mx = fmaxf(mx, r[e]);
        float den = 0.f, mine = 0.f;
#pragma unroll
        for (int e = 0; e < 16; ++e) { const float ex = __expf(r[e] - mx); den += ex; mine = (lane == e) ? ex : mine; }
        if (lane < 16) aff[(size_t)lane * TT + t] = mine / den;
    }
}

DI void select_phase(const Params& p, LAS unsigned char* lds, int wave, int lane) {
    const int wk = blockIdx.x;
    if (wk >= 32) { expert_down_weights(p, lds, (wk - 32) * 8 + wave, ((int)gridDim.x - 32) * 8, wave, lane); return; }
    const int tid = TIDX(wave);
    const int trunk = wk >> 4, e = wk & 15;
    const int Tn = trunk ? 16384 : 32768, tbase = trunk ? TP : 0, cap = Tn / 8;
    const unsigned* col = (const unsigned*)(p.ws + WS_AFF) + (size_t)e * TT + tbase;
    LAS unsigned* hist = (LAS unsigned*)lds;
    LAS unsigned* ctl = (LAS unsigned*)(lds + 1024);
    LAS unsigned* wcnt = (LAS unsigned*)(lds + 2048);
    unsigned prefix = 0, remaining = (unsigned)cap;
    for (int pass = 0; pass < 4; ++pass) {
        const int shift = 24 - 8 * pass;
        for (int i = tid; i < 256; i += NTHR) hist[i] = 0u;
        __syncthreads();
        for (int i = tid; i < Tn; i += NTHR) {
            const unsigned bits = col[i];
            if (pass == 0 || (bits >> (shift + 8)) == prefix) atomicAdd((unsigned*)(hist + ((bits >> shift) & 255u)), 1u);
        }
        __syncthreads();
        if (wave == 0) {
            const unsigned h0 = hist[4 * lane], h1 = hist[4 * lane + 1], h2 = hist[4 * lane + 2], h3 = hist[4 * lane + 3], tot = h0 + h1 + h2 + h3;
            unsigned v = tot;
#pragma unroll
            for (int o = 1; o < 64; o <<= 1) { const unsigned t = __shfl_down(v, o); if (lane + o < 64) v += t; }
            const unsigned excl = v - tot;
            if (excl < remaining && remaining <= excl + tot) {
                unsigned cum = excl; int b;
                if (cum + h3 >= remaining) b = 3; else { cum += h3; if (cum + h2 >= remaining) b = 2; else { cum += h2; if (cum + h1 >= remaining) b = 1; else { cum += h1; b = 0; } } }
                ctl[0] = (prefix << 8) | (unsigned)(4 * lane + b); ctl[1] = remaining - cum;
            }
        }
        __syncthreads();
        prefix = ctl[0]; remaining = ctl[1];
        __syncthreads();
    }
    const unsigned thr = prefix, need_eq = remaining;
    int* idx = (int*)(p.ws + WS_IDX) + e * SLOTS_E + (trunk ? 4096 : 0);
    int* inv = (int*)(p.ws + WS_INV) + (size_t)e * TT + tbase;
    const int slot0 = e * SLOTS_E + (trunk ? 4096 : 0);
    float* gate = (float*)(p.ws + WS_GATE) + e * SLOTS_E + (trunk ? 4096 : 0);
    unsigned base_gt = 0, base_eq = 0;
    for (int b0 = 0; b0 < Tn; b0 += 4 * NTHR) {
        const u32x4 bits4 = *(const u32x4*)(col + b0 + 4 * tid);
        const unsigned bits[4] = {bits4.x, bits4.y, bits4.z, bits4.w};
        unsigned packed = 0;
#pragma unroll
        for (int j = 0; j < 4; ++j) packed += (bits[j] > thr ? 1u : 0u) + (bits[j] == thr ? 0x10000u : 0u);
        unsigned v = packed;
#pragma unroll
        for (int o = 1; o < 64; o <<= 1) { const unsigned t = __shfl_up(v, o); if (lane >= o) v += t; }
        if (lane == 63) wcnt[wave] = v;
        __syncthreads();
        unsigned off = 0, tot = 0;
#pragma unroll
        for (int w2 = 0; w2 < 8; ++w2) { const unsigned cnt = wcnt[w2]; off += (w2 < wave) ? cnt : 0u; tot += cnt; }
        const unsigned ex = off + (v - packed);
        unsigned gt_before = base_gt + (ex & 0xffffu), eq_before = base_eq + (ex >> 16);
        int invv[4];
#pragma unroll
        for (int j = 0; j < 4; ++j) {
            const bool gt = bits[j] > thr, eq = bits[j] == thr;
            const bool sel = gt || (eq && eq_before < need_eq);
            const unsigned pos = gt_before + (eq_before < need_eq ? eq_before : need_eq);
            const bool ok = sel && pos < (unsigned)cap;
            if (ok) { idx[pos] = tbase + b0 + 4 * tid + j; gate[pos] = __uint_as_float(bits[j]); }
            invv[j] = ok ? slot0 + (int)pos : -1;
            gt_before += gt ? 1u : 0u; eq_before += eq ? 1u : 0u;
        }
        *(i32x4*)(inv + b0 + 4 * tid) = (i32x4){invv[0], invv[1], invv[2], invv[3]};
        base_gt += tot & 0xffffu; base_eq += tot >> 16;
        __syncthreads();
    }
}

DI void ln2_phase(const Params& p, int gw, int NGW, int lane) {
    f32x4 gg[4], bb[4];
#pragma unroll
    for (int j = 0; j < 4; ++j) { gg[j] = ((const f32x4*)p.in[16])[64 * j + lane]; bb[j] = ((const f32x4*)p.in[17])[64 * j + lane]; }
    const int* inv = (const int*)(p.ws + WS_INV); const bf16_t* eo = (const bf16_t*)(p.ws + WS_EO);
    for (int t = gw; t < TT; t += NGW) {
        f32x4* orow = (f32x4*)(p.out + (size_t)t * DM) + lane;
        f32x4 v[4]; float s = 0.f;
#pragma unroll
        for (int j = 0; j < 4; ++j) v[j] = orow[64 * j];
        const int myslot = lane < 16 ? inv[(size_t)lane * TT + t] : -1;
        for (int e = 0; e < 16; ++e) {
            const int sl = __shfl(myslot, e);
            if (sl >= 0) {
                const u32x2* er = (const u32x2*)(eo + (size_t)sl * DM) + lane;
#pragma unroll
                for (int j = 0; j < 4; ++j) { const u32x2 w = er[64 * j]; v[j][0] += bflo(w.x); v[j][1] += bfhi(w.x); v[j][2] += bflo(w.y); v[j][3] += bfhi(w.y); }
            }
        }
#pragma unroll
        for (int j = 0; j < 4; ++j) s += (v[j][0] + v[j][1]) + (v[j][2] + v[j][3]);
        const float mean = wave_sum(s) * (1.0f / DM); float s2 = 0.f;
#pragma unroll
        for (int j = 0; j < 4; ++j) { v[j] = v[j] - mean; s2 += (v[j][0] * v[j][0] + v[j][1] * v[j][1]) + (v[j][2] * v[j][2] + v[j][3] * v[j][3]); }
        const float rstd = 1.0f / sqrtf(wave_sum(s2) * (1.0f / DM) + LN_EPS);
#pragma unroll
        for (int j = 0; j < 4; ++j) orow[64 * j] = v[j] * rstd * gg[j] + bb[j];
    }
}

constexpr size_t WS_CTL = 19 * MiB;
#define XB_TMO      128
#define XB_XCNT(j)  (256  + 64 * (j))
#define XB_XSUB(j)  (1280 + 64 * (j))
#define XB_XGEN(j)  (2304 + 64 * (j))
#define XB_TOP      3328
#define XB_TOPGEN   3392
#define XCD_BAR_WORDS 3456
#define XB_SPIN_CAP (1u << 18)
DI unsigned xb_ld(unsigned* p)              { return __hip_atomic_load(p, __ATOMIC_RELAXED, __HIP_MEMORY_SCOPE_AGENT); }
DI unsigned xb_add(unsigned* p, unsigned v) { return __hip_atomic_fetch_add(p, v, __ATOMIC_RELAXED, __HIP_MEMORY_SCOPE_AGENT); }
DI unsigned xb_xcc_id() { return (unsigned)__builtin_amdgcn_s_getreg((3 << 11) | 20) & 0xFu; }
#define XB_SPIN(cond, bar) do { unsigned _sp = 0; while (cond) { __builtin_amdgcn_s_sleep(1); \
    if ((++_sp & 255u) == 0u) { if (xb_ld(&(bar)[XB_TMO])) break; if (_sp > XB_SPIN_CAP) { atomicAdd(&(bar)[XB_TMO], 1u); break; } } } } while (0)
struct XcdBarrier { unsigned* bar; unsigned x; volatile LAS unsigned* st; };
DI void xcd_barrier_complete(unsigned* bar, unsigned x, unsigned& nloc, unsigned& nx) {
    const unsigned G = gridDim.x * gridDim.y * gridDim.z;
    unsigned sum, cnt, mine, sp = 0u;
    for (;;) {
        sum = 0u; cnt = 0u; mine = 0u;
#pragma unroll
        for (unsigned j = 0; j < 16; ++j) { const unsigned c = xb_ld(&bar[XB_XCNT(j)]); sum += c; cnt += (c > 0u) ? 1u : 0u; mine = (j == x) ? c : mine; }
        if (sum == G) break;
        __builtin_amdgcn_s_sleep(1);
        if ((++sp & 255u) == 0u) { if (xb_ld(&bar[XB_TMO])) break; if (sp > XB_SPIN_CAP) { atomicAdd(&bar[XB_TMO], 1u); break; } }
    }
    nloc = mine > 0u ? mine : 1u; nx = cnt > 0u ? cnt : 1u;
}
DI void xcd_barrier(const XcdBarrier& b, int wave) {
    asm volatile("s_waitcnt vmcnt(0)" ::: "memory");
    __syncthreads();
    if (wave == 0 && lane_id() == 0) {
        unsigned* bar = b.bar;
        __builtin_amdgcn_s_waitcnt(0);
        unsigned nloc = b.st[0], nx = b.st[1];
        if (nloc == 0u) { xcd_barrier_complete(bar, b.x, nloc, nx); b.st[0] = nloc; b.st[1] = nx; }
        const unsigned old = xb_add(&bar[XB_XSUB(b.x)], 1u);
        const unsigned gen = old / nloc;
        if (old + 1u == (gen + 1u) * nloc) {
            __builtin_amdgcn_fence(__ATOMIC_RELEASE, "agent");
            asm volatile("s_waitcnt vmcnt(0)" ::: "memory");
            const unsigned og = xb_add(&bar[XB_TOP], 1u);
            const unsigned tg = og / nx;
            if (og + 1u == (tg + 1u) * nx) xb_add(&bar[XB_TOPGEN], 1u);
            else XB_SPIN(xb_ld(&bar[XB_TOPGEN]) == tg, bar);
            __builtin_amdgcn_fence(__ATOMIC_ACQUIRE, "agent");
            xb_add(&bar[XB_XGEN(b.x)], 1u);
            asm volatile("s_waitcnt vmcnt(0)" ::: "memory");
        } else {
            XB_SPIN(xb_ld(&bar[XB_XGEN(b.x)]) == gen, bar);
            __builtin_amdgcn_fence(__ATOMIC_ACQUIRE, "agent");
            asm volatile("s_waitcnt vmcnt(0)" ::: "memory");
        }
    }
    __syncthreads();
}

__global__ void __launch_bounds__(NTHR, 2) fwd_megakernel(Params p) {
    extern __shared__ __attribute__((aligned(16))) unsigned char lds_raw[];
    LAS unsigned char* lds = (LAS unsigned char*)lds_raw;
    cg::grid_group grid = cg::this_grid();
    const int wave_k = __builtin_amdgcn_readfirstlane((int)threadIdx.x >> 6);
    XcdBarrier xb; xb.bar = (unsigned*)(p.ws + WS_CTL); xb.x = xb_xcc_id(); xb.st = (volatile LAS unsigned*)(lds + LDS_BYTES - 64);
    if (wave_k == 0 && lane_id() == 0) { xb.st[0] = 0u; xb.st[1] = 0u; (void)xb_add(&xb.bar[XB_XCNT(xb.x)], 1u); }
    __syncthreads();
#define GSYNC() xcd_barrier(xb, wave_k)
#define IDS() const int lane = lane_id(), wave = wave_k; \
    const int G = gridDim.x, gw = blockIdx.x * 8 + wave, NGW = G * 8; (void)lane; (void)gw; (void)NGW; (void)G;
    { IDS(); phase0(p, lds, gw, NGW, wave, lane); }
    grid.sync();
    {
        IDS();
        pg8::SchedPlain S; S.init(TT, 3072, G, (int)blockIdx.x);
        pg8::EpiProj E{(bf16_t*)(p.ws + WS_P), (const float*)(p.ws + WS_ROPE)};
        pg8::gemm_phase<pg8::EpiProj, pg8::SchedPlain>(lds, (const bf16_t*)(p.ws + WS_XB), (const bf16_t*)(p.ws + WS_WI), DM, S, E, wave);
    }
    GSYNC();
    conv_phase(p, wave_k);
    { IDS(); const int vcu = (G % 8 == 0) ? ((int)blockIdx.x % 8) * (G / 8) + (int)blockIdx.x / 8 : (int)blockIdx.x;
      attn_phase(p, lds, vcu * 8 + wave, NGW, wave, lane); }
    GSYNC();
    { IDS(); ssd_state_phase(p, lds, wave, lane); }
    GSYNC();
    ssd_scan_phase(p, wave_k);
    GSYNC();
    { IDS(); ssd_out_phase(p, lds, wave, lane); }
    GSYNC();
    { IDS(); gate_phase(p, gw, NGW, lane); }
    GSYNC();
    { IDS(); expert_gu_weights_phase(p, lds, gw, NGW, wave, lane); }
    __syncthreads();
    {
        IDS();
        pg8::SchedPlain S; S.init(TT, DM, G, (int)blockIdx.x);
        pg8::EpiOut E{p};
        pg8::gemm_phase<pg8::EpiOut, pg8::SchedPlain>(lds, (const bf16_t*)(p.ws + WS_MIX), (const bf16_t*)(p.ws + WS_WO), DM, S, E, wave);
    }
    GSYNC();
    { IDS(); ln1_router_phase(p, lds, gw, NGW, wave, lane); }
    GSYNC();
    { IDS(); select_phase(p, lds, wave, lane); }
    GSYNC();
    {
        IDS();
        const int* idx = (const int*)(p.ws + WS_IDX);
        pg8::SchedGrouped<22, true> S{G, (int)blockIdx.x, idx};
        pg8::EpiGU E{p.ws + WS_HID};
        pg8::gemm_phase<pg8::EpiGU, pg8::SchedGrouped<22, true>, true>(lds, (const bf16_t*)(p.ws + WS_X1B), (const bf16_t*)(p.ws + WS_WGU), DM / 2, S, E, wave);
    }
    GSYNC();
    {
        IDS();
        const int* idx = (const int*)(p.ws + WS_IDX);
        const float* gate = (const float*)(p.ws + WS_GATE);
        pg8::SchedGrouped<4, false> S{G, (int)blockIdx.x, idx};
        pg8::EpiDown E{(bf16_t*)(p.ws + WS_EO), gate};
        pg8::gemm_phase<pg8::EpiDown, pg8::SchedGrouped<4, false>, true>(lds, (const bf16_t*)(p.ws + WS_HID), (const bf16_t*)(p.ws + WS_WD), FF / 2, S, E, wave);
    }
    GSYNC();
    { IDS(); ln2_phase(p, gw, NGW, lane); }
#undef IDS
}

extern "C" void kernel_launch(void* const* d_in, const int* in_sizes, int n_in, void* d_out, int out_size, void* d_ws, size_t ws_size, hipStream_t stream) {
    static int grid_blocks = 0;
    if (grid_blocks == 0) {
        if (n_in != 18 || ws_size < WS_END || out_size != TT * DM) { fprintf(stderr, "kernel_launch: unexpected shapes (n_in %d out %d ws %zu)\n", n_in, out_size, ws_size); grid_blocks = -1; return; }
        int dev = 0, cus = 0, per_cu = 0;
        hipGetDevice(&dev);
        hipDeviceGetAttribute(&cus, hipDeviceAttributeMultiprocessorCount, dev);
        if (hipFuncSetAttribute((const void*)fwd_megakernel, hipFuncAttributeMaxDynamicSharedMemorySize, LDS_BYTES) != hipSuccess) { fprintf(stderr, "kernel_launch: hipFuncSetAttribute failed\n"); }
        hipOccupancyMaxActiveBlocksPerMultiprocessor(&per_cu, (const void*)fwd_megakernel, NTHR, LDS_BYTES);
        if (per_cu < 1) per_cu = 1;
        (void)hipGetLastError();
        grid_blocks = cus * per_cu;
    }
    if (grid_blocks < 0) return;
    Params p{};
    for (int i = 0; i < 18; ++i) p.in[i] = (const float*)d_in[i];
    p.out = (float*)d_out; p.ws = (unsigned char*)d_ws;
    if (hipMemsetAsync((char*)d_ws + WS_CTL, 0, 16384, stream) != hipSuccess) { fprintf(stderr, "kernel_launch: hipMemsetAsync failed\n"); return; }
    void* args[] = {&p};
    hipError_t e = hipLaunchCooperativeKernel((void*)fwd_megakernel, dim3(grid_blocks), dim3(NTHR), args, LDS_BYTES, stream);
    if (e != hipSuccess) fprintf(stderr, "cooperative launch failed: %s (grid %d)\n", hipGetErrorString(e), grid_blocks);
}
```

Measured before the change: 2.454 ms.

## Narrow intermediates to bf16/fp8 and restructure several phases in the megakernel

Stores the mixer residual to a bf16 buffer instead of fp32 output and the expert-down outputs as scaled fp8 instead of bf16, so the LayerNorm phases read fewer bytes. Processes two tokens per wave in the dt-projection and router phases, using a butterfly transpose-reduce for the 16 dot products. Also reworks the conv phase into a sliding-window register stream, reuses B fragments across groups of four SSD units, and keeps the expert-choice column bits in registers across radix-select passes. These changes cut memory traffic and redundant loads, at the cost of fp8 rounding in the expert outputs and higher register pressure.

```diff
diff --git a/kernel.hip b/kernel.hip
--- a/kernel.hip
+++ b/kernel.hip
@@ -43,9 +43,11 @@
 constexpr size_t WS_YB = WS_P + 10 * TILE_BYTES;
 constexpr size_t WS_INV = 16 * MiB;
 constexpr size_t WS_WD = 20 * MiB;
-constexpr size_t WS_WGU = 108 * MiB;
-constexpr size_t WS_EO = 212 * MiB;
-constexpr size_t WS_X1B = 308 * MiB;
+constexpr size_t WS_H = 248 * MiB;
+constexpr size_t WS_X1H = 64 * MiB;
+constexpr size_t WS_WGU = 160 * MiB;
+constexpr size_t WS_EO = 160 * MiB;
+constexpr size_t WS_X1B = 352 * MiB;
 constexpr size_t WS_HID = 404 * MiB;
 constexpr size_t WS_END = 668 * MiB;
 
@@ -58,7 +60,7 @@
 DI unsigned pk2(float lo, float hi) { const f32x2v f = {lo, hi}; return __builtin_bit_cast(unsigned, __builtin_convertvector(f, bf16x2v)); }
 DI unsigned pk4_f8(float a, float b, float c, float d) { int w = 0; w = __builtin_amdgcn_cvt_pk_fp8_f32(a, b, w, false); w = __builtin_amdgcn_cvt_pk_fp8_f32(c, d, w, true); return (unsigned)w; }
 DI i32x8 cat8(bf16x8 lo, bf16x8 hi) { const i32x4 a = __builtin_bit_cast(i32x4, lo), b = __builtin_bit_cast(i32x4, hi); return __builtin_shufflevector(a, b, 0, 1, 2, 3, 4, 5, 6, 7); }
-constexpr float WGU_SCALE = 32.0f, WD_SCALE = 64.0f;
+constexpr float WGU_SCALE = 32.0f, WD_SCALE = 64.0f, EO_SCALE = 16.0f;
 DI float bflo(unsigned u) { return __uint_as_float(u << 16); }
 DI float bfhi(unsigned u) { return __uint_as_float(u & 0xffff0000u); }
 DI float wave_sum(float v) {
@@ -78,6 +80,7 @@
 }
 DI float silu_f(float x) { return x * __builtin_amdgcn_rcpf(1.0f + __expf(-x)); }
 #define LDS_WAIT() asm volatile("s_waitcnt lgkmcnt(0)" ::: "memory")
+#define LDS_BARRIER() do { asm volatile("s_waitcnt lgkmcnt(0)" ::: "memory"); __builtin_amdgcn_s_barrier(); asm volatile("" ::: "memory"); } while (0)
 
 struct Params { const float* in[18]; float* out; unsigned char* ws; };
 DI int lane_id() { int l = (int)__builtin_amdgcn_mbcnt_hi(~0u, __builtin_amdgcn_mbcnt_lo(~0u, 0u)); asm volatile("" : "+v"(l)); return l; }
@@ -264,14 +267,15 @@
 #pragma unroll
             for (int m = 0; m < 4; ++m) {
                 const int row = u.pm * BM + ai * HALF + wr * 64 + m * 16 + fr;
-                const float* xr = xrow_ptr(p, row); float* orow = p.out + (size_t)row * DM;
+                const float* xr = xrow_ptr(p, row); bf16_t* orow = (bf16_t*)(p.ws + WS_H) + (size_t)row * DM;
 #pragma unroll
                 for (int bj = 0; bj < 2; ++bj)
 #pragma unroll
                     for (int n = 0; n < 2; ++n) {
                         const int col = u.pn * BM + bj * HALF + wc * 32 + 16 * n + 4 * fq;
                         const f32x4 xv = *(const f32x4*)(xr + col);
-                        *(f32x4*)(orow + col) = xv * ALPHA + acc[ai][bj][m][n];
+                        const f32x4 hv = xv * ALPHA + acc[ai][bj][m][n];
+                        u32x2 w; w.x = pk2(hv[0], hv[1]); w.y = pk2(hv[2], hv[3]); *(u32x2*)(orow + col) = w;
                     }
             }
     }
@@ -296,20 +300,20 @@
 };
 struct EpiDown {
     static constexpr bool PERM = true;
-    bf16_t* eo; const float* gate;
+    unsigned char* eo; const float* gate;
     DI void operator()(const f32x4 (&acc)[2][2][4][2], const Unit& u, int wr, int wc, int fr, int fq) const {
 #pragma unroll
         for (int ai = 0; ai < 2; ++ai)
 #pragma unroll
             for (int m = 0; m < 4; ++m) {
                 const int slot = u.pm * BM + ai * HALF + wr * 64 + m * 16 + fr;
-                const float gv = gate[slot] * (1.0f / WD_SCALE);
-                bf16_t* orow = eo + (size_t)slot * DM + u.pn * BM + wc * 32 + 8 * fq;
+                const float gv = gate[slot] * (EO_SCALE / WD_SCALE);
+                unsigned char* orow = eo + (size_t)slot * DM + u.pn * BM + wc * 32 + 8 * fq;
 #pragma unroll
                 for (int bj = 0; bj < 2; ++bj) {
                     const f32x4 v0 = acc[ai][bj][m][0] * gv, v1 = acc[ai][bj][m][1] * gv;
-                    u32x4 w; w.x = pk2(v0[0], v0[1]); w.y = pk2(v0[2], v0[3]); w.z = pk2(v1[0], v1[1]); w.w = pk2(v1[2], v1[3]);
-                    *(u32x4*)(orow + bj * HALF) = w;
+                    u32x2 w; w.x = pk4_f8(v0[0], v0[1], v0[2], v0[3]); w.y = pk4_f8(v1[0], v1[1], v1[2], v1[3]);
+                    *(u32x2*)(orow + bj * HALF) = w;
                 }
             }
     }
@@ -356,6 +360,31 @@
         for (int j = 0; j < 4; ++j) { const f32x4 w = *(const LAS f32x4*)(wT + e * 1024 + 256 * j + 4 * lane); a += v[j][0] * w[0] + v[j][1] * w[1] + v[j][2] * w[2] + v[j][3] * w[3]; }
         r[e] = wave_sum(a);
     }
+}
+
+DI int ecol(int lane) { return ((lane & 1) << 3) | ((lane & 2) << 1) | ((lane & 4) >> 1) | ((lane & 8) >> 3); }
+DI float treduce16(float (&a)[16], int lane) {
+#pragma unroll
+    for (int k = 0; k < 4; ++k) {
+        const int n2 = 8 >> k; const bool bit = (lane >> k) & 1;
+#pragma unroll
+        for (int i = 0; i < 8; ++i) if (i < n2) { const float lo = a[i], hi = a[i + n2]; const float send = bit ? lo : hi, keep = bit ? hi : lo; a[i] = keep + __shfl_xor(send, 1 << k); }
+    }
+    float r = a[0]; r += __shfl_xor(r, 16); r += __shfl_xor(r, 32);
+    return r;
+}
+DI void dot16x2(const f32x4 (&va)[4], const f32x4 (&vb)[4], const LAS float* wT, int lane, float& ra, float& rb) {
+    float a[16], b[16];
+#pragma unroll
+    for (int e = 0; e < 16; ++e) {
+        float x = 0.f, y = 0.f;
+        asm volatile("" ::: "memory");
+#pragma unroll
+        for (int j = 0; j < 4; ++j) { const f32x4 w = *(const LAS f32x4*)(wT + e * 1024 + 256 * j + 4 * lane);
+            x += va[j][0] * w[0] + va[j][1] * w[1] + va[j][2] * w[2] + va[j][3] * w[3]; y += vb[j][0] * w[0] + vb[j][1] * w[1] + vb[j][2] * w[2] + vb[j][3] * w[3]; }
+        a[e] = x; b[e] = y;
+    }
+    ra = treduce16(a, lane); rb = treduce16(b, lane);
 }
 
 DI void phase0(const Params& p, LAS unsigned char* lds, int gw, int NGW, int wave, int lane) {
@@ -386,22 +415,22 @@
     for (int id = tid; id < 16384; id += NTHR) { const int k = id >> 4, e = id & 15; wT[e * 1024 + k] = p.in[2][(size_t)k * INW + 3072 + e]; }
     __syncthreads();
     const float* dtb = p.in[5];
-    float bias = 0.f;
-    if (lane < 16) bias = dtb[lane];
+    const int ec = ecol(lane);
+    const float bias = dtb[ec];
     bf16_t* xb = (bf16_t*)(p.ws + WS_XB); float* dtout = (float*)(p.ws + WS_DT);
-    for (int t = gw; t < TT; t += NGW) {
-        const f32x4* xr = (const f32x4*)xrow_ptr(p, t) + lane;
-        f32x4 v[4];
-#pragma unroll
-        for (int j = 0; j < 4; ++j) v[j] = xr[64 * j];
-        u32x2* o8 = (u32x2*)(xb + (size_t)t * DM) + lane;
-#pragma unroll
-        for (int j = 0; j < 4; ++j) { u32x2 w; w.x = pk2(v[j][0], v[j][1]); w.y = pk2(v[j][2], v[j][3]); o8[64 * j] = w; }
-        float r[16]; dot16(v, wT, lane, r);
-        float mine = 0.f;
-#pragma unroll
-        for (int e = 0; e < 16; ++e) mine = (lane == e) ? r[e] : mine;
-        if (lane < 16) { const float z = mine + bias; dtout[(size_t)t * 16 + lane] = fmaxf(z, 0.f) + log1pf(__expf(-fabsf(z))); }
+#pragma unroll 2
+    for (int t = gw; t < TT; t += 2 * NGW) {
+        const int t2 = (t + NGW < TT) ? t + NGW : t;
+        const f32x4* xra = (const f32x4*)xrow_ptr(p, t) + lane; const f32x4* xrb = (const f32x4*)xrow_ptr(p, t2) + lane;
+        f32x4 va[4], vb[4];
+#pragma unroll
+        for (int j = 0; j < 4; ++j) { va[j] = xra[64 * j]; vb[j] = xrb[64 * j]; }
+        u32x2* oa = (u32x2*)(xb + (size_t)t * DM) + lane; u32x2* ob = (u32x2*)(xb + (size_t)t2 * DM) + lane;
+#pragma unroll
+        for (int j = 0; j < 4; ++j) { u32x2 w; w.x = pk2(va[j][0], va[j][1]); w.y = pk2(va[j][2], va[j][3]); oa[64 * j] = w; w.x = pk2(vb[j][0], vb[j][1]); w.y = pk2(vb[j][2], vb[j][3]); ob[64 * j] = w; }
+        float ra, rb; dot16x2(va, vb, wT, lane, ra, rb);
+        if (lane < 16) { const float za = ra + bias, zb = rb + bias;
+            dtout[(size_t)t * 16 + ec] = fmaxf(za, 0.f) + log1pf(__expf(-fabsf(za))); dtout[(size_t)t2 * 16 + ec] = fmaxf(zb, 0.f) + log1pf(__expf(-fabsf(zb))); }
     }
 }
 
@@ -418,24 +447,33 @@
     for (int e = 0; e < 8; ++e) b[e] = cb[ch + e];
     const bf16_t* src = (const bf16_t*)(p.ws + WS_P) + (size_t)(8 + tile) * TILE_ELEMS + cit;
     bf16_t* dst = (bf16_t*)(p.ws + WS_XC) + (size_t)tile * TILE_ELEMS + cit;
-    for (int it = tid; it < TT * 128; it += nthr) {
-        const int t = it >> 7;
+    const int seg = tid >> 7, nseg = nthr >> 7, L = (TT + nseg - 1) / nseg;
+    const int t0 = seg * L, t1 = (t0 + L < TT) ? t0 + L : TT;
+    if (t0 >= t1) return;
+#define CONV_ROW(tt) (((tt) >= 0 && (tt) < TT) ? *(const u32x4*)(src + (size_t)(tt) * 256) : (u32x4){0u, 0u, 0u, 0u})
+    u32x4 r0 = CONV_ROW(t0 - 2), r1 = CONV_ROW(t0 - 1), r2 = CONV_ROW(t0), r3 = CONV_ROW(t0 + 1), r4 = CONV_ROW(t0 + 2);
+#pragma unroll 8
+    for (int t = t0; t < t1; ++t) {
+        const u32x4 rn = CONV_ROW(t + 3);
         const int S = t < TP ? 4096 : 8192, s = t & (S - 1);
         float a[8];
 #pragma unroll
         for (int e = 0; e < 8; ++e) a[e] = b[e];
+        const u32x4 rows[5] = {r0, r1, r2, r3, r4};
 #pragma unroll
         for (int j = 0; j < 5; ++j) {
             const int sj = s + j - 2;
             if (sj >= 0 && sj < S) {
-                const u32x4 v = *(const u32x4*)(src + (size_t)(t + j - 2) * 256);
+                const u32x4 v = rows[j];
                 a[0] += bflo(v.x) * w[j][0]; a[1] += bfhi(v.x) * w[j][1]; a[2] += bflo(v.y) * w[j][2]; a[3] += bfhi(v.y) * w[j][3];
                 a[4] += bflo(v.z) * w[j][4]; a[5] += bfhi(v.z) * w[j][5]; a[6] += bflo(v.w) * w[j][6]; a[7] += bfhi(v.w) * w[j][7];
             }
         }
         u32x4 o; o.x = pk2(silu_f(a[0]), silu_f(a[1])); o.y = pk2(silu_f(a[2]), silu_f(a[3])); o.z = pk2(silu_f(a[4]), silu_f(a[5])); o.w = pk2(silu_f(a[6]), silu_f(a[7]));
         *(u32x4*)(dst + (size_t)t * 256) = o;
-    }
+        r0 = r1; r1 = r2; r2 = r3; r3 = r4; r4 = rn;
+    }
+#undef CONV_ROW
 }
 
 DI bf16x8 tr_pair(const LAS bf16_t* lo, const LAS bf16_t* hi) {
@@ -486,6 +524,7 @@
         ATT_LOADS(1, vb[1], kb[1]);
 #pragma unroll
         for (int i = 0; i < 4; ++i) { const int id = lane + 64 * i; *(LAS u32x4*)(Vn0 + (id >> 3) * 72 + 8 * (id & 7)) = vb[0][i]; }
+#pragma unroll
         for (int s3 = 0; s3 < 30; s3 += 3) {
 #pragma unroll
           for (int u = 0; u < 3; ++u) {
@@ -608,20 +647,25 @@
     const float* dtb = (const float*)(p.ws + WS_DT);
     const bf16_t* XCb = (const bf16_t*)(p.ws + WS_XC);
     bf16_t* Sl = (bf16_t*)(p.ws + WS_SLOC); float* decv = (float*)(p.ws + WS_DEC);
-    int it = (gridDim.x % 8 == 0) ? ((int)blockIdx.x % 8) * ((int)gridDim.x / 8) + (int)blockIdx.x / 8 : (int)blockIdx.x;
-    if (it >= N_SSD_UNITS) return;
+    const int vcu0 = (gridDim.x % 8 == 0) ? ((int)blockIdx.x % 8) * ((int)gridDim.x / 8) + (int)blockIdx.x / 8 : (int)blockIdx.x;
+#define SSD_UNIT_OFA(s_) ([&]{ const int cgi_ = vcu0 + (int)gridDim.x * ((s_) >> 2); return cgi_ < 768 ? ((cgi_ >> 1) * 8 + (cgi_ & 1) * 4 + ((s_) & 3)) : -1; }())
+    int st_ = 0;
+    int it = SSD_UNIT_OFA(0);
+    if (it < 0) return;
     SsdUnit I = ssd_decode(p, it);
     float pf0 = 0.f, pf1 = 0.f, pb0 = 0.f, pb1 = 0.f; u32x4 xv[2], bv[4];
-#define SSD_LOADS_A(I) do { \
+    bf16x8 bfr[4];
+#define SSD_LOADS_A(I, fresh_) do { \
         if (w == 0) { const float* d_ = dtb + (size_t)((I).tok0 + 2 * lane) * 16 + (I).h; pf0 = d_[0]; pb0 = d_[8]; pf1 = d_[16]; pb1 = d_[24]; } \
         _Pragma("unroll") for (int i = 0; i < 2; ++i) { const int id = tid + NTHR * i, l = id >> 3, pc = id & 7; \
             xv[i] = *(const u32x4*)(XCb + (size_t)((I).h >> 2) * TILE_ELEMS + (size_t)((I).tok0 + l) * 256 + ((I).h & 3) * 64 + 8 * pc); } \
-        _Pragma("unroll") for (int i = 0; i < 4; ++i) { const int id = tid + NTHR * i, l = id >> 4, ncn = id & 15; \
-            bv[i] = *(const u32x4*)(XCb + 2 * TILE_ELEMS + (size_t)((I).tok0 + l) * 256 + (I).g * 128 + 8 * ncn); } } while (0)
-    SSD_LOADS_A(I);
-    for (; it < N_SSD_UNITS; it += gridDim.x) {
+        if (fresh_) { _Pragma("unroll") for (int i = 0; i < 4; ++i) { const int id = tid + NTHR * i, l = id >> 4, ncn = id & 15; \
+            bv[i] = *(const u32x4*)(XCb + 2 * TILE_ELEMS + (size_t)((I).tok0 + l) * 256 + (I).g * 128 + 8 * ncn); } } } while (0)
+    SSD_LOADS_A(I, true);
+    for (; it >= 0; ) {
+        const bool fresh = (st_ & 3) == 0;
         if (w == 0) ssd_scan_chunk2(pf0, pf1, pb0, pb1, I.Af, I.Ab, acsf, acsb, dtsf, dtsb, lane);
-        __syncthreads();
+        LDS_BARRIER();
         const float aendf = acsf[127], aendb = acsb[0];
 #pragma unroll
         for (int i = 0; i < 2; ++i) {
@@ -629,24 +673,29 @@
             *(LAS u32x4*)(Xf + l * 72 + 8 * pc) = scale8(xv[i], dtsf[l] * __expf(aendf - acsf[l]));
             *(LAS u32x4*)(Xb + l * 72 + 8 * pc) = scale8(xv[i], dtsb[l] * __expf(aendb - acsb[l]));
         }
-#pragma unroll
-        for (int i = 0; i < 4; ++i) { const int id = tid + NTHR * i; *(LAS u32x4*)(Bn + (id >> 4) * 136 + 8 * (id & 15)) = bv[i]; }
+        if (fresh) {
+#pragma unroll
+            for (int i = 0; i < 4; ++i) { const int id = tid + NTHR * i; *(LAS u32x4*)(Bn + (id >> 4) * 136 + 8 * (id & 15)) = bv[i]; }
+        }
         const int itf = I.itf, itb = I.itb;
-        const int itn = it + gridDim.x;
-        if (itn < N_SSD_UNITS) { I = ssd_decode(p, itn); SSD_LOADS_A(I); }
-        __syncthreads();
+        ++st_;
+        it = SSD_UNIT_OFA(st_);
+        if (it >= 0) { I = ssd_decode(p, it); SSD_LOADS_A(I, (st_ & 3) == 0); }
+        LDS_BARRIER();
+        if (fresh) {
+#pragma unroll
+            for (int ks = 0; ks < 4; ++ks) { const LAS bf16_t* br = Bn + (32 * ks + 8 * q + qp) * 136 + 16 * w + 4 * pp; bfr[ks] = tr_pair(br, br + 4 * 136); }
+        }
         bf16_t* sof = Sl + (size_t)itf * 8192 + 16 * w + 4 * q; bf16_t* sob = Sl + (size_t)itb * 8192 + 16 * w + 4 * q;
 #pragma unroll
         for (int pt = 0; pt < 4; ++pt) {
             f32x4 af = {0.f, 0.f, 0.f, 0.f}, ab = {0.f, 0.f, 0.f, 0.f};
 #pragma unroll
             for (int ks = 0; ks < 4; ++ks) {
-                const LAS bf16_t* br = Bn + (32 * ks + 8 * q + qp) * 136 + 16 * w + 4 * pp;
                 const LAS bf16_t* xrf = Xf + (32 * ks + 8 * q + qp) * 72 + 16 * pt + 4 * pp;
                 const LAS bf16_t* xrb = Xb + (32 * ks + 8 * q + qp) * 72 + 16 * pt + 4 * pp;
-                const bf16x8 bfr = tr_pair(br, br + 4 * 136);
-                af = __builtin_amdgcn_mfma_f32_16x16x32_bf16(bfr, tr_pair(xrf, xrf + 4 * 72), af, 0, 0, 0);
-                ab = __builtin_amdgcn_mfma_f32_16x16x32_bf16(bfr, tr_pair(xrb, xrb + 4 * 72), ab, 0, 0, 0);
+                af = __builtin_amdgcn_mfma_f32_16x16x32_bf16(bfr[ks], tr_pair(xrf, xrf + 4 * 72), af, 0, 0, 0);
+                ab = __builtin_amdgcn_mfma_f32_16x16x32_bf16(bfr[ks], tr_pair(xrb, xrb + 4 * 72), ab, 0, 0, 0);
             }
             u32x2 o; o.x = pk2(af[0], af[1]); o.y = pk2(af[2], af[3]); *(u32x2*)(sof + (16 * pt + c) * 128) = o;
             o.x = pk2(ab[0], ab[1]); o.y = pk2(ab[2], ab[3]); *(u32x2*)(sob + (16 * pt + c) * 128) = o;
@@ -654,6 +703,7 @@
         if (tid == 0) { decv[itf] = __expf(aendf); decv[itb] = __expf(aendb); }
     }
 #undef SSD_LOADS_A
+#undef SSD_UNIT_OFA
 }
 DI void ssd_scan_phase(const Params& p, int wave) {
     unsigned* Sl = (unsigned*)(p.ws + WS_SLOC); const float* decv = (const float*)(p.ws + WS_DEC);
@@ -680,25 +730,31 @@
     const float* dtb = (const float*)(p.ws + WS_DT);
     const bf16_t* XCb = (const bf16_t*)(p.ws + WS_XC);
     const bf16_t* Sl = (const bf16_t*)(p.ws + WS_SLOC);
-    int it = (gridDim.x % 8 == 0) ? ((int)blockIdx.x % 8) * ((int)gridDim.x / 8) + (int)blockIdx.x / 8 : (int)blockIdx.x;
-    if (it >= N_SSD_UNITS) return;
+    const int vcu0 = (gridDim.x % 8 == 0) ? ((int)blockIdx.x % 8) * ((int)gridDim.x / 8) + (int)blockIdx.x / 8 : (int)blockIdx.x;
+#define SSD_UNIT_OF(s_) ([&]{ const int cgi_ = vcu0 + (int)gridDim.x * ((s_) >> 2); return cgi_ < 768 ? ((cgi_ >> 1) * 8 + (cgi_ & 1) * 4 + ((s_) & 3)) : -1; }())
+    int st_ = 0;
+    int it = SSD_UNIT_OF(0);
+    if (it < 0) return;
     SsdUnit I = ssd_decode(p, it);
     float pf0 = 0.f, pf1 = 0.f, pb0 = 0.f, pb1 = 0.f; u32x4 xv[2], bv[4], svf[2], svb[2]; bf16x8 Cn[4];
-#define SSD_LOADS_C(I) do { \
+    bf16x8 Cf[4]; f32x4 Gt[8];
+#define SSD_LOADS_C(I, fresh_) do { \
         if (w == 0) { const float* d_ = dtb + (size_t)((I).tok0 + 2 * lane) * 16 + (I).h; pf0 = d_[0]; pb0 = d_[8]; pf1 = d_[16]; pb1 = d_[24]; } \
         _Pragma("unroll") for (int i = 0; i < 2; ++i) { const int id = tid + NTHR * i, l = id >> 3, pc = id & 7; \
             xv[i] = *(const u32x4*)(XCb + (size_t)((I).h >> 2) * TILE_ELEMS + (size_t)((I).tok0 + l) * 256 + ((I).h & 3) * 64 + 8 * pc); \
             svf[i] = *(const u32x4*)(Sl + (size_t)(I).itf * 8192 + (size_t)id * 8); svb[i] = *(const u32x4*)(Sl + (size_t)(I).itb * 8192 + (size_t)id * 8); } \
+        if (fresh_) { \
         _Pragma("unroll") for (int i = 0; i < 4; ++i) { const int id = tid + NTHR * i, l = id >> 4, ncn = id & 15; \
             bv[i] = *(const u32x4*)(XCb + 2 * TILE_ELEMS + (size_t)((I).tok0 + l) * 256 + (I).g * 128 + 8 * ncn); } \
         { const bf16_t* cr = XCb + 3 * TILE_ELEMS + (size_t)((I).tok0 + 16 * w + c) * 256 + (I).g * 128 + 8 * q; \
-          _Pragma("unroll") for (int ks = 0; ks < 4; ++ks) Cn[ks] = *(const bf16x8*)(cr + 32 * ks); } } while (0)
-    SSD_LOADS_C(I);
+          _Pragma("unroll") for (int ks = 0; ks < 4; ++ks) Cn[ks] = *(const bf16x8*)(cr + 32 * ks); } } } while (0)
+    SSD_LOADS_C(I, true);
     int par = 0;
-    for (; it < N_SSD_UNITS; it += gridDim.x, par ^= 1) {
+    for (; it >= 0; par ^= 1) {
+        const bool fresh = (st_ & 3) == 0;
         LAS float* acsf = (LAS float*)(lds + par * 2048); LAS float* acsb = acsf + 128; LAS float* dtsf = acsf + 256; LAS float* dtsb = acsf + 384;
         if (w == 0) ssd_scan_chunk2(pf0, pf1, pb0, pb1, I.Af, I.Ab, acsf, acsb, dtsf, dtsb, lane);
-        __syncthreads();
+        LDS_BARRIER();
 #pragma unroll
         for (int i = 0; i < 2; ++i) {
             const int id = tid + NTHR * i, l = id >> 3, pc = id & 7;
@@ -707,15 +763,24 @@
             *(LAS u32x4*)(Sf + (id >> 4) * 136 + 8 * (id & 15)) = svf[i];
             *(LAS u32x4*)(Sb + (id >> 4) * 136 + 8 * (id & 15)) = svb[i];
         }
-#pragma unroll
-        for (int i = 0; i < 4; ++i) { const int id = tid + NTHR * i; *(LAS u32x4*)(Bn + (id >> 4) * 136 + 8 * (id & 15)) = bv[i]; }
-        bf16x8 Cf[4];
-#pragma unroll
-        for (int ks = 0; ks < 4; ++ks) Cf[ks] = Cn[ks];
+        if (fresh) {
+#pragma unroll
+            for (int i = 0; i < 4; ++i) { const int id = tid + NTHR * i; *(LAS u32x4*)(Bn + (id >> 4) * 136 + 8 * (id & 15)) = bv[i]; }
+#pragma unroll
+            for (int ks = 0; ks < 4; ++ks) Cf[ks] = Cn[ks];
+        }
         const int tok0 = I.tok0, hh = I.h;
-        const int itn = it + gridDim.x;
-        if (itn < N_SSD_UNITS) { I = ssd_decode(p, itn); SSD_LOADS_C(I); }
-        __syncthreads();
+        ++st_;
+        it = SSD_UNIT_OF(st_);
+        if (it >= 0) { I = ssd_decode(p, it); SSD_LOADS_C(I, (st_ & 3) == 0); }
+        LDS_BARRIER();
+        if (fresh) {
+#pragma unroll
+            for (int stt = 0; stt < 8; ++stt) { f32x4 G = {0.f, 0.f, 0.f, 0.f};
+#pragma unroll
+                for (int ks = 0; ks < 4; ++ks) G = __builtin_amdgcn_mfma_f32_16x16x32_bf16(*(const LAS bf16x8*)(Bn + (16 * stt + c) * 136 + 32 * ks + 8 * q), Cf[ks], G, 0, 0, 0);
+                Gt[stt] = G; }
+        }
         {
             const int l = 16 * w + c;
             const float alf = acsf[l], alb = acsb[l];
@@ -731,14 +796,13 @@
                 accf[pt] = a * __expf(alf); accb[pt] = b * __expf(alb);
             }
             const int spd = w >> 1;
+#pragma unroll
             for (int sp = 0; sp < 4; ++sp) {
                 f32x4 Mf[2], Mb[2];
 #pragma unroll
                 for (int hx = 0; hx < 2; ++hx) {
                     const int st = 2 * sp + hx;
-                    f32x4 G = {0.f, 0.f, 0.f, 0.f};
-#pragma unroll
-                    for (int ks = 0; ks < 4; ++ks) G = __builtin_amdgcn_mfma_f32_16x16x32_bf16(*(const LAS bf16x8*)(Bn + (16 * st + c) * 136 + 32 * ks + 8 * q), Cf[ks], G, 0, 0, 0);
+                    const f32x4 G = Gt[st];
 #pragma unroll
                     for (int j = 0; j < 4; ++j) {
                         const int sx = 16 * st + 4 * q + j;
@@ -762,15 +826,15 @@
                 }
             }
             bf16_t* yrf = (bf16_t*)(p.ws + WS_YF) + hh * 64 + (size_t)(tok0 + l) * 512 + 4 * q;
-            bf16_t* yrb = (bf16_t*)(p.ws + WS_YB) + hh * 64 + (size_t)(tok0 + l) * 512 + 4 * q;
 #pragma unroll
             for (int pt = 0; pt < 4; ++pt) {
-                u32x2 o; o.x = pk2(accf[pt][0], accf[pt][1]); o.y = pk2(accf[pt][2], accf[pt][3]); *(u32x2*)(yrf + 16 * pt) = o;
-                o.x = pk2(accb[pt][0], accb[pt][1]); o.y = pk2(accb[pt][2], accb[pt][3]); *(u32x2*)(yrb + 16 * pt) = o;
+                const f32x4 ys = accf[pt] + accb[pt];
+                u32x2 o; o.x = pk2(ys[0], ys[1]); o.y = pk2(ys[2], ys[3]); *(u32x2*)(yrf + 16 * pt) = o;
             }
         }
     }
 #undef SSD_LOADS_C
+#undef SSD_UNIT_OF
 }
 
 DI void gate_phase(const Params& p, int gw, int NGW, int lane) {
@@ -782,8 +846,9 @@
     float nw[8];
 #pragma unroll
     for (int e = 0; e < 8; ++e) nw[e] = p.in[8][8 * lane + e];
+#pragma unroll 8
     for (int t = gw; t < TT; t += NGW) {
-        const u32x4 a = *(const u32x4*)(yf + (size_t)t * 512 + 8 * lane), b = *(const u32x4*)(yb + (size_t)t * 512 + 8 * lane);
+        const u32x4 a = *(const u32x4*)(yf + (size_t)t * 512 + 8 * lane); const u32x4 b = {0u, 0u, 0u, 0u};
         const u32x4 x = *(const u32x4*)(xh + (size_t)t * 256), z = *(const u32x4*)(zt + (size_t)t * 256);
         float y[8];
         y[0] = (bflo(a.x) + bflo(b.x) + D * bflo(x.x)) * silu_f(bflo(z.x)); y[1] = (bfhi(a.x) + bfhi(b.x) + D * bfhi(x.x)) * silu_f(bfhi(z.x));
@@ -800,21 +865,52 @@
     }
 }
 
+struct TrItem { const float* src; unsigned char* dst; };
+template <class F> DI void transpose_items_f8(F item_of, int first, int count, int step, int ldw, int ldt, float scale, LAS float* scr, int lane) {
+    if (first >= count) return;
+    float cur[32], nxt[32];
+    TrItem I = item_of(first);
+#pragma unroll
+    for (int i = 0; i < 32; ++i) cur[i] = I.src[(size_t)(2 * i + (lane >> 5)) * ldw + (lane & 31)];
+    for (int it = first; it < count; it += step) {
+        const int itn = it + step; TrItem In = I;
+        if (itn < count) { In = item_of(itn);
+#pragma unroll
+            for (int i = 0; i < 32; ++i) nxt[i] = In.src[(size_t)(2 * i + (lane >> 5)) * ldw + (lane & 31)]; }
+#pragma unroll
+        for (int i = 0; i < 32; ++i) scr[(2 * i + (lane >> 5)) * 33 + (lane & 31)] = cur[i] * scale;
+        LDS_WAIT();
+        const int c = lane & 7;
+#pragma unroll
+        for (int j = 0; j < 4; ++j) { const int n = (lane >> 3) + 8 * j; const LAS float* sp = scr + (8 * c) * 33 + n;
+            u32x2 o; o.x = pk4_f8(sp[0 * 33], sp[1 * 33], sp[2 * 33], sp[3 * 33]); o.y = pk4_f8(sp[4 * 33], sp[5 * 33], sp[6 * 33], sp[7 * 33]);
+            *(u32x2*)(I.dst + (size_t)n * ldt + 8 * c) = o; }
+        LDS_WAIT();
+#pragma unroll
+        for (int i = 0; i < 32; ++i) cur[i] = nxt[i];
+        I = In;
+    }
+}
 DI void expert_gu_weights_phase(const Params& p, LAS unsigned char* lds, int gw, int NGW, int wave, int lane) {
     LAS float* scr = (LAS float*)(lds + wave * 16384);
-    for (int it = gw; it < 16 * 2816; it += NGW) {
+    const float* Wg = p.in[13]; const float* Wu = p.in[14]; unsigned char* WT = p.ws + WS_WGU;
+    auto item_of = [=](int it) {
         const int e = it / 2816, r = it % 2816;
-        const int isup = r >= 1408, rr = isup ? r - 1408 : r, kb = rr / 88, nb = rr % 88, n0 = 32 * nb;
-        const float* W = (isup ? p.in[14] : p.in[13]) + (size_t)e * DM * FF;
-        transpose_item_f8(W, FF, 64 * kb, n0, p.ws + WS_WGU, DM, e * 5632 + 256 * (n0 >> 7) + (n0 & 127) + (isup ? 128 : 0), WGU_SCALE, scr, lane);
-    }
+        const int isup = r >= 1408, rr = isup ? r - 1408 : r, kb = rr / 88, nb = rr % 88, n0 = 32 * nb, k0 = 64 * kb;
+        TrItem I; I.src = (isup ? Wu : Wg) + (size_t)e * DM * FF + (size_t)k0 * FF + n0;
+        I.dst = WT + (size_t)(e * 5632 + 256 * (n0 >> 7) + (n0 & 127) + (isup ? 128 : 0)) * DM + k0;
+        return I; };
+    transpose_items_f8(item_of, gw, 16 * 2816, NGW, FF, DM, WGU_SCALE, scr, lane);
 }
 DI void expert_down_weights(const Params& p, LAS unsigned char* lds, int vw, int NVW, int wave, int lane) {
     LAS float* scr = (LAS float*)(lds + 4096 + wave * 16384);
-    for (int it = vw; it < 16 * 1408; it += NVW) {
+    const float* Wdn = p.in[15]; unsigned char* WT = p.ws + WS_WD;
+    auto item_of = [=](int it) {
         const int e = it / 1408, rr = it % 1408, kb = rr / 32, nb = rr % 32;
-        transpose_item_f8(p.in[15] + (size_t)e * FF * DM, DM, 64 * kb, 32 * nb, p.ws + WS_WD, FF, e * 1024 + 32 * nb, WD_SCALE, scr, lane);
-    }
+        TrItem I; I.src = Wdn + (size_t)e * FF * DM + (size_t)(64 * kb) * DM + 32 * nb;
+        I.dst = WT + (size_t)(e * 1024 + 32 * nb) * FF + 64 * kb;
+        return I; };
+    transpose_items_f8(item_of, vw, 16 * 1408, NVW, DM, FF, WD_SCALE, scr, lane);
 }
 
 DI void ln1_router_phase(const Params& p, LAS unsigned char* lds, int gw, int NGW, int wave, int lane) {
@@ -826,30 +922,35 @@
 #pragma unroll
     for (int j = 0; j < 4; ++j) { gg[j] = ((const f32x4*)p.in[10])[64 * j + lane]; bb[j] = ((const f32x4*)p.in[11])[64 * j + lane]; }
     unsigned char* x1b = p.ws + WS_X1B; float* aff = (float*)(p.ws + WS_AFF);
-    for (int t = gw; t < TT; t += NGW) {
-        f32x4* orow = (f32x4*)(p.out + (size_t)t * DM) + lane;
-        f32x4 v[4]; float s = 0.f;
-#pragma unroll
-        for (int j = 0; j < 4; ++j) { v[j] = orow[64 * j]; s += (v[j][0] + v[j][1]) + (v[j][2] + v[j][3]); }
-        const float mean = wave_sum(s) * (1.0f / DM); float s2 = 0.f;
-#pragma unroll
-        for (int j = 0; j < 4; ++j) { v[j] = v[j] - mean; s2 += (v[j][0] * v[j][0] + v[j][1] * v[j][1]) + (v[j][2] * v[j][2] + v[j][3] * v[j][3]); }
-        const float rstd = 1.0f / sqrtf(wave_sum(s2) * (1.0f / DM) + LN_EPS);
-        unsigned* o4 = (unsigned*)(x1b + (size_t)t * DM) + lane;
+    const int ec = ecol(lane);
+#pragma unroll 2
+    for (int t = gw; t < TT; t += 2 * NGW) {
+        const int t2 = (t + NGW < TT) ? t + NGW : t;
+        const u32x2* hra = (const u32x2*)((const bf16_t*)(p.ws + WS_H) + (size_t)t * DM) + lane; const u32x2* hrb = (const u32x2*)((const bf16_t*)(p.ws + WS_H) + (size_t)t2 * DM) + lane;
+        f32x4 va[4], vb[4]; float sa = 0.f, sb = 0.f;
+#pragma unroll
+        for (int j = 0; j < 4; ++j) { const u32x2 wa = hra[64 * j], wb = hrb[64 * j]; va[j] = (f32x4){bflo(wa.x), bfhi(wa.x), bflo(wa.y), bfhi(wa.y)}; vb[j] = (f32x4){bflo(wb.x), bfhi(wb.x), bflo(wb.y), bfhi(wb.y)}; sa += (va[j][0] + va[j][1]) + (va[j][2] + va[j][3]); sb += (vb[j][0] + vb[j][1]) + (vb[j][2] + vb[j][3]); }
+        const float meana = wave_sum(sa) * (1.0f / DM), meanb = wave_sum(sb) * (1.0f / DM); float qa = 0.f, qb = 0.f;
+#pragma unroll
+        for (int j = 0; j < 4; ++j) { va[j] = va[j] - meana; vb[j] = vb[j] - meanb;
+            qa += (va[j][0] * va[j][0] + va[j][1] * va[j][1]) + (va[j][2] * va[j][2] + va[j][3] * va[j][3]); qb += (vb[j][0] * vb[j][0] + vb[j][1] * vb[j][1]) + (vb[j][2] * vb[j][2] + vb[j][3] * vb[j][3]); }
+        const float rstda = 1.0f / sqrtf(wave_sum(qa) * (1.0f / DM) + LN_EPS), rstdb = 1.0f / sqrtf(wave_sum(qb) * (1.0f / DM) + LN_EPS);
+        unsigned* o4a = (unsigned*)(x1b + (size_t)t * DM) + lane; unsigned* o4b = (unsigned*)(x1b + (size_t)t2 * DM) + lane;
+        u32x2* oha = (u32x2*)((bf16_t*)(p.ws + WS_X1H) + (size_t)t * DM) + lane; u32x2* ohb = (u32x2*)((bf16_t*)(p.ws + WS_X1H) + (size_t)t2 * DM) + lane;
 #pragma unroll
         for (int j = 0; j < 4; ++j) {
-            v[j] = v[j] * rstd * gg[j] + bb[j];
-            orow[64 * j] = v[j] * ALPHA;
-            o4[64 * j] = pk4_f8(v[j][0], v[j][1], v[j][2], v[j][3]);
-        }
-        float r[16]; dot16(v, wT, lane, r);
-        float mx = r[0];
-#pragma unroll
-        for (int e = 1; e < 16; ++e) mx = fmaxf(mx, r[e]);
-        float den = 0.f, mine = 0.f;
-#pragma unroll
-        for (int e = 0; e < 16; ++e) { const float ex = __expf(r[e] - mx); den += ex; mine = (lane == e) ? ex : mine; }
-        if (lane < 16) aff[(size_t)lane * TT + t] = mine / den;
+            va[j] = va[j] * rstda * gg[j] + bb[j]; vb[j] = vb[j] * rstdb * gg[j] + bb[j];
+            { u32x2 wv; wv.x = pk2(va[j][0], va[j][1]); wv.y = pk2(va[j][2], va[j][3]); oha[64 * j] = wv; wv.x = pk2(vb[j][0], vb[j][1]); wv.y = pk2(vb[j][2], vb[j][3]); ohb[64 * j] = wv; }
+            o4a[64 * j] = pk4_f8(va[j][0], va[j][1], va[j][2], va[j][3]); o4b[64 * j] = pk4_f8(vb[j][0], vb[j][1], vb[j][2], vb[j][3]);
+        }
+        float ra, rb; dot16x2(va, vb, wT, lane, ra, rb);
+        float ma = ra, mb = rb;
+#pragma unroll
+        for (int o = 1; o < 16; o <<= 1) { ma = fmaxf(ma, __shfl_xor(ma, o)); mb = fmaxf(mb, __shfl_xor(mb, o)); }
+        const float ea = __expf(ra - ma), eb = __expf(rb - mb); float da = ea, db = eb;
+#pragma unroll
+        for (int o = 1; o < 16; o <<= 1) { da += __shfl_xor(da, o); db += __shfl_xor(db, o); }
+        if (lane < 16) { aff[(size_t)ec * TT + t] = ea / da; aff[(size_t)ec * TT + t2] = eb / db; }
     }
 }
 
@@ -863,14 +964,20 @@
     LAS unsigned* hist = (LAS unsigned*)lds;
     LAS unsigned* ctl = (LAS unsigned*)(lds + 1024);
     LAS unsigned* wcnt = (LAS unsigned*)(lds + 2048);
+    const int nblk = Tn / (4 * NTHR);
+    u32x4 cv[16];
+#pragma unroll
+    for (int k = 0; k < 16; ++k) cv[k] = (k < nblk) ? *(const u32x4*)(col + 4 * NTHR * k + 4 * tid) : (u32x4){0u, 0u, 0u, 0u};
     unsigned prefix = 0, remaining = (unsigned)cap;
     for (int pass = 0; pass < 4; ++pass) {
         const int shift = 24 - 8 * pass;
         for (int i = tid; i < 256; i += NTHR) hist[i] = 0u;
         __syncthreads();
-        for (int i = tid; i < Tn; i += NTHR) {
-            const unsigned bits = col[i];
-            if (pass == 0 || (bits >> (shift + 8)) == prefix) atomicAdd((unsigned*)(hist + ((bits >> shift) & 255u)), 1u);
+#pragma unroll
+        for (int k = 0; k < 16; ++k) if (k < nblk) {
+            const unsigned bb4[4] = {cv[k].x, cv[k].y, cv[k].z, cv[k].w};
+#pragma unroll
+            for (int j = 0; j < 4; ++j) if (pass == 0 || (bb4[j] >> (shift + 8)) == prefix) atomicAdd((unsigned*)(hist + ((bb4[j] >> shift) & 255u)), 1u);
         }
         __syncthreads();
         if (wave == 0) {
@@ -895,20 +1002,21 @@
     const int slot0 = e * SLOTS_E + (trunk ? 4096 : 0);
     float* gate = (float*)(p.ws + WS_GATE) + e * SLOTS_E + (trunk ? 4096 : 0);
     unsigned base_gt = 0, base_eq = 0;
-    for (int b0 = 0; b0 < Tn; b0 += 4 * NTHR) {
-        const u32x4 bits4 = *(const u32x4*)(col + b0 + 4 * tid);
-        const unsigned bits[4] = {bits4.x, bits4.y, bits4.z, bits4.w};
+#pragma unroll
+    for (int k = 0; k < 16; ++k) if (k < nblk) {
+        const int b0 = 4 * NTHR * k;
+        const unsigned bits[4] = {cv[k].x, cv[k].y, cv[k].z, cv[k].w};
         unsigned packed = 0;
 #pragma unroll
         for (int j = 0; j < 4; ++j) packed += (bits[j] > thr ? 1u : 0u) + (bits[j] == thr ? 0x10000u : 0u);
         unsigned v = packed;
 #pragma unroll
         for (int o = 1; o < 64; o <<= 1) { const unsigned t = __shfl_up(v, o); if (lane >= o) v += t; }
-        if (lane == 63) wcnt[wave] = v;
+        if (lane == 63) wcnt[(k & 1) * 8 + wave] = v;
         __syncthreads();
         unsigned off = 0, tot = 0;
 #pragma unroll
-        for (int w2 = 0; w2 < 8; ++w2) { const unsigned cnt = wcnt[w2]; off += (w2 < wave) ? cnt : 0u; tot += cnt; }
+        for (int w2 = 0; w2 < 8; ++w2) { const unsigned cnt = wcnt[(k & 1) * 8 + w2]; off += (w2 < wave) ? cnt : 0u; tot += cnt; }
         const unsigned ex = off + (v - packed);
         unsigned gt_before = base_gt + (ex & 0xffffu), eq_before = base_eq + (ex >> 16);
         int invv[4];
@@ -924,7 +1032,6 @@
         }
         *(i32x4*)(inv + b0 + 4 * tid) = (i32x4){invv[0], invv[1], invv[2], invv[3]};
         base_gt += tot & 0xffffu; base_eq += tot >> 16;
-        __syncthreads();
     }
 }
 
@@ -932,19 +1039,31 @@
     f32x4 gg[4], bb[4];
 #pragma unroll
     for (int j = 0; j < 4; ++j) { gg[j] = ((const f32x4*)p.in[16])[64 * j + lane]; bb[j] = ((const f32x4*)p.in[17])[64 * j + lane]; }
-    const int* inv = (const int*)(p.ws + WS_INV); const bf16_t* eo = (const bf16_t*)(p.ws + WS_EO);
+    const int* inv = (const int*)(p.ws + WS_INV); const unsigned char* eo = p.ws + WS_EO;
+    const bf16_t* x1h = (const bf16_t*)(p.ws + WS_X1H);
+    u32x2 nv[4]; int nslot;
+    { const int t0 = gw < TT ? gw : 0; const u32x2* r0 = (const u32x2*)(x1h + (size_t)t0 * DM) + lane;
+#pragma unroll
+      for (int j = 0; j < 4; ++j) nv[j] = r0[64 * j];
+      nslot = lane < 16 ? inv[(size_t)lane * TT + t0] : -1; }
     for (int t = gw; t < TT; t += NGW) {
         f32x4* orow = (f32x4*)(p.out + (size_t)t * DM) + lane;
         f32x4 v[4]; float s = 0.f;
 #pragma unroll
-        for (int j = 0; j < 4; ++j) v[j] = orow[64 * j];
-        const int myslot = lane < 16 ? inv[(size_t)lane * TT + t] : -1;
+        for (int j = 0; j < 4; ++j) v[j] = (f32x4){bflo(nv[j].x), bfhi(nv[j].x), bflo(nv[j].y), bfhi(nv[j].y)} * ALPHA;
+        const int myslot = nslot;
+        { const int tn = t + NGW; if (tn < TT) { const u32x2* rn = (const u32x2*)(x1h + (size_t)tn * DM) + lane;
+#pragma unroll
+            for (int j = 0; j < 4; ++j) nv[j] = rn[64 * j];
+            nslot = lane < 16 ? inv[(size_t)lane * TT + tn] : -1; } }
         for (int e = 0; e < 16; ++e) {
             const int sl = __shfl(myslot, e);
             if (sl >= 0) {
-                const u32x2* er = (const u32x2*)(eo + (size_t)sl * DM) + lane;
-#pragma unroll
-                for (int j = 0; j < 4; ++j) { const u32x2 w = er[64 * j]; v[j][0] += bflo(w.x); v[j][1] += bfhi(w.x); v[j][2] += bflo(w.y); v[j][3] += bfhi(w.y); }
+                const unsigned* er = (const unsigned*)(eo + (size_t)sl * DM) + lane;
+#pragma unroll
+                for (int j = 0; j < 4; ++j) { const int w = (int)er[64 * j];
+                    v[j][0] += __builtin_amdgcn_cvt_f32_fp8(w, 0) * (1.0f / EO_SCALE); v[j][1] += __builtin_amdgcn_cvt_f32_fp8(w, 1) * (1.0f / EO_SCALE);
+                    v[j][2] += __builtin_amdgcn_cvt_f32_fp8(w, 2) * (1.0f / EO_SCALE); v[j][3] += __builtin_amdgcn_cvt_f32_fp8(w, 3) * (1.0f / EO_SCALE); }
             }
         }
 #pragma unroll
@@ -1073,7 +1192,7 @@
         const int* idx = (const int*)(p.ws + WS_IDX);
         const float* gate = (const float*)(p.ws + WS_GATE);
         pg8::SchedGrouped<4, false> S{G, (int)blockIdx.x, idx};
-        pg8::EpiDown E{(bf16_t*)(p.ws + WS_EO), gate};
+        pg8::EpiDown E{p.ws + WS_EO, gate};
         pg8::gemm_phase<pg8::EpiDown, pg8::SchedGrouped<4, false>, true>(lds, (const bf16_t*)(p.ws + WS_HID), (const bf16_t*)(p.ws + WS_WD), FF / 2, S, E, wave);
     }
     GSYNC();
```

Result: faster. 2.132 ms (-13.1%).
